# Kernel optimization log

Hardware: AMD Instinct MI355X
Metric: run time of the kernel (lower is better)

## Reference

```python
"""One layer of a hybrid autoregressive decoder trunk, followed by the final RMSNorm.

Sub-layer 1 (Griffin-style gated parallel merge):
    RMSNorm -> ONE combined input projection whose columns are split among
      * native sparse attention (NSA) with 8 query heads, 2 KV groups and three branches
        (compressed blocks, gathered top-k selected blocks, banded sliding window).
        Each branch has its own K/V columns. The branches are combined by per-head
        sigmoid gates.
      * chunked causal gMLP spatial gating: 4 channel groups, each with a 128x128
        lower-triangular position-mixing matrix inside 128-token chunks.
      * two D_MODEL-wide per-channel sigmoid merge gates, one per branch.
    Each branch is projected to D_MODEL, gated, and summed; then ONE output projection
    and a residual add.
Sub-layer 2: RMSNorm -> 4-head cross-attention into 256 memory tokens -> residual add.
Sub-layer 3: RMSNorm -> PEER product-key retrieval over 128^2 single-neuron experts
    (8 heads, top-16) -> residual add.
Final RMSNorm.

Inputs:  x (BATCH, SEQ, D_MODEL), mem (BATCH, 256, D_MODEL), plus weights.
Output:  (BATCH, SEQ, D_MODEL).
No positional encoding is used (NoPE).
"""
import jax, jax.numpy as jnp
from jax import lax
import numpy as np

D_MODEL = 1024
BATCH = 2
SEQ = 8192
DEPTH = 1

MEM_LEN = 256

NSA_HEADS = 8
NSA_HEAD_DIM = 64
NSA_KV_GROUPS = 2
NSA_HEADS_PER_GROUP = NSA_HEADS // NSA_KV_GROUPS
NSA_WIDTH = NSA_HEADS * NSA_HEAD_DIM
KV_WIDTH = NSA_KV_GROUPS * NSA_HEAD_DIM
NSA_GATE_WIDTH = NSA_HEADS * 3
CMP_BLOCK = 32
CMP_STRIDE = 16
CMP_HIDDEN = 256
SLC_BLOCK = 64
SLC_TOPN = 16
WINDOW = 512
Q_BLOCK = 128
FORCE_BONUS = 1e4

GMLP_WIDTH = 512
GMLP_GROUPS = 4
GMLP_GROUP_DIM = GMLP_WIDTH // GMLP_GROUPS
GMLP_CHUNK = 128

N_BRANCHES = 2
IN_SPLITS = (NSA_WIDTH, KV_WIDTH, KV_WIDTH, KV_WIDTH, KV_WIDTH, KV_WIDTH, KV_WIDTH,
             NSA_GATE_WIDTH, GMLP_WIDTH, GMLP_WIDTH, N_BRANCHES * D_MODEL)
IN_PROJ_WIDTH = NSA_WIDTH + 6 * KV_WIDTH + NSA_GATE_WIDTH + 2 * GMLP_WIDTH + N_BRANCHES * D_MODEL

XATTN_HEADS = 4
XATTN_HEAD_DIM = D_MODEL // XATTN_HEADS

PEER_HEADS = 8
PEER_KEYS = 128
PEER_EXPERTS = PEER_KEYS * PEER_KEYS
PEER_QUERY_DIM = 256
PEER_HALF = PEER_QUERY_DIM // 2
PEER_TOPK = 16
PEER_TOKEN_CHUNK = 128

NORM_EPS = 1e-6
NEG_INF = -1e30
TINY = 1e-30


def rms_norm(x, g):
    xf = x.astype(jnp.float32)
    y = xf * lax.rsqrt(jnp.mean(xf * xf, axis=-1, keepdims=True) + NORM_EPS)
    return (y * g.astype(jnp.float32)).astype(x.dtype)


def masked_softmax(s, mask):
    """Softmax over the last axis in float32; fully masked rows give zeros."""
    s = jnp.where(mask, s.astype(jnp.float32), NEG_INF)
    m = jnp.max(s, axis=-1, keepdims=True)
    p = jnp.where(mask, jnp.exp(s - m), 0.0)
    return p / jnp.maximum(jnp.sum(p, axis=-1, keepdims=True), TINY)


def gelu(x):
    return jax.nn.gelu(x, approximate=False)


def compress_tokens(tok, pe, w1, b1, w2):
    """NSA compression: overlapping blocks (length CMP_BLOCK, stride CMP_STRIDE) + intra-block
    position encoding -> 2-layer MLP -> one key/value per block.
    tok (B,S,G,dk) -> (B,Nc,G,dk), block i covers tokens [i*d, i*d+l)."""
    B, S, G, dk = tok.shape
    r = CMP_BLOCK // CMP_STRIDE
    n_chunks = S // CMP_STRIDE
    n_cmp = n_chunks - r + 1
    chunks = tok.reshape(B, n_chunks, CMP_STRIDE, G, dk)
    blocks = jnp.concatenate([chunks[:, j:j + n_cmp] for j in range(r)], axis=2)
    blocks = blocks + pe[None, None, :, None, :]
    flat = blocks.transpose(0, 1, 3, 2, 4).reshape(B, n_cmp, G, CMP_BLOCK * dk)
    return gelu(flat @ w1 + b1) @ w2


def nsa_attention(q, kc, vc, ks, vs, kw, vw, gates,
                  cmp_pe_k, cmp_w1_k, cmp_b1_k, cmp_w2_k,
                  cmp_pe_v, cmp_w1_v, cmp_b1_v, cmp_w2_v):
    """q (B,S,G,R,dk); kc..vw (B,S,G,dk); gates (B,S,G,R,3). Returns (B,S,NSA_WIDTH)."""
    B, S, G, R, dk = q.shape
    scale = dk ** -0.5
    k_cmp = compress_tokens(kc, cmp_pe_k, cmp_w1_k, cmp_b1_k, cmp_w2_k)
    v_cmp = compress_tokens(vc, cmp_pe_v, cmp_w1_v, cmp_b1_v, cmp_w2_v)
    n_cmp = k_cmp.shape[1]
    n_slc = S // SLC_BLOCK
    n_sel = min(SLC_TOPN, n_slc)
    n_qblk = S // Q_BLOCK

    k_blocks = ks.reshape(B, n_slc, SLC_BLOCK, G, dk).transpose(0, 3, 1, 2, 4)
    v_blocks = vs.reshape(B, n_slc, SLC_BLOCK, G, dk).transpose(0, 3, 1, 2, 4)
    pad = ((0, 0), (WINDOW, 0), (0, 0), (0, 0))
    kw_pad = jnp.pad(kw, pad)
    vw_pad = jnp.pad(vw, pad)

    c_start = jnp.arange(n_cmp) * CMP_STRIDE
    j_start = jnp.arange(n_slc) * SLC_BLOCK
    ov = jnp.clip(jnp.minimum(c_start[:, None] + CMP_BLOCK, j_start[None, :] + SLC_BLOCK)
                  - jnp.maximum(c_start[:, None], j_start[None, :]), 0, None)
    overlap = ov.astype(jnp.float32) / CMP_BLOCK
    cmp_end = c_start + CMP_BLOCK - 1
    blk = jnp.arange(n_slc)
    b_ix = jnp.arange(B)[:, None, None, None]
    g_ix = jnp.arange(G)[None, :, None, None]

    def one_block(i):
        q0 = i * Q_BLOCK
        qb = lax.dynamic_slice_in_dim(q, q0, Q_BLOCK, axis=1)
        gb = lax.dynamic_slice_in_dim(gates, q0, Q_BLOCK, axis=1)
        t = q0 + jnp.arange(Q_BLOCK)

        s_c = jnp.einsum('bqgrd,bcgd->bgrqc', qb, k_cmp) * scale
        mask_c = cmp_end[None, :] <= t[:, None]
        p_c = masked_softmax(s_c, mask_c)
        o_c = jnp.einsum('bgrqc,bcgd->bqgrd', p_c.astype(v_cmp.dtype), v_cmp)

        imp = jnp.einsum('bgrqc,cj->bgqj', p_c, overlap)
        allowed = blk[None, :] * SLC_BLOCK <= t[:, None]
        cur = (t // SLC_BLOCK)[:, None]
        forced = (blk[None, :] == 0) | (blk[None, :] == cur) | (blk[None, :] == cur - 1)
        score = jnp.where(forced & allowed, FORCE_BONUS, jnp.where(allowed, imp, NEG_INF))
        top_score, idx = lax.top_k(score, n_sel)
        valid_blk = top_score > 0.5 * NEG_INF

        kb = k_blocks[b_ix, g_ix, idx]
        vb = v_blocks[b_ix, g_ix, idx]
        n_tok = n_sel * SLC_BLOCK
        s_s = jnp.einsum('bqgrd,bgqnkd->bgrqnk', qb, kb) * scale
        tok_pos = idx[..., None] * SLC_BLOCK + jnp.arange(SLC_BLOCK)
        mask_s = valid_blk[..., None] & (tok_pos <= t[None, None, :, None, None])
        p_s = masked_softmax(s_s.reshape(B, G, R, Q_BLOCK, n_tok),
                             mask_s.reshape(B, G, 1, Q_BLOCK, n_tok))
        o_s = jnp.einsum('bgrqm,bgqmd->bqgrd', p_s.astype(vb.dtype),
                         vb.reshape(B, G, Q_BLOCK, n_tok, dk))

        kwb = lax.dynamic_slice_in_dim(kw_pad, q0, Q_BLOCK + WINDOW, axis=1)
        vwb = lax.dynamic_slice_in_dim(vw_pad, q0, Q_BLOCK + WINDOW, axis=1)
        s_pos = q0 - WINDOW + jnp.arange(Q_BLOCK + WINDOW)
        diff = t[:, None] - s_pos[None, :]
        mask_w = (s_pos >= 0)[None, :] & (diff >= 0) & (diff < WINDOW)
        s_w = jnp.einsum('bqgrd,bkgd->bgrqk', qb, kwb) * scale
        p_w = masked_softmax(s_w, mask_w)
        o_w = jnp.einsum('bgrqk,bkgd->bqgrd', p_w.astype(vwb.dtype), vwb)

        return gb[..., 0:1] * o_c + gb[..., 1:2] * o_s + gb[..., 2:3] * o_w

    out = lax.map(one_block, jnp.arange(n_qblk))
    return out.transpose(1, 0, 2, 3, 4, 5).reshape(B, S, G * R * dk)


def chunked_gmlp(u_raw, v_raw, ln_g, ln_b, ws, bs):
    """gMLP spatial gating inside 128-token chunks, causal per chunk.
    u_raw, v_raw (B,S,GMLP_WIDTH); ws (G,C,C); bs (G,C). Returns (B,S,GMLP_WIDTH)."""
    B, S, W = u_raw.shape
    u = gelu(u_raw)
    v = gelu(v_raw).astype(jnp.float32)
    mu = jnp.mean(v, axis=-1, keepdims=True)
    var = jnp.mean(jnp.square(v - mu), axis=-1, keepdims=True)
    v = ((v - mu) * lax.rsqrt(var + NORM_EPS) * ln_g + ln_b).astype(u.dtype)
    v = v.reshape(B, S // GMLP_CHUNK, GMLP_CHUNK, GMLP_GROUPS, GMLP_GROUP_DIM)
    causal = jnp.tril(jnp.ones((GMLP_CHUNK, GMLP_CHUNK), dtype=ws.dtype))
    s = jnp.einsum('gts,bcsgd->bctgd', ws * causal, v) + bs.T[None, None, :, :, None]
    return u * s.reshape(B, S, W)


def memory_cross_attention(hn, mn, w_xq, w_xkv, w_xo):
    """hn (B,S,D), mn (B,M,D) -> (B,S,D); 4 heads, no mask over memory."""
    B, S, D = hn.shape
    M = mn.shape[1]
    q = (hn @ w_xq).reshape(B, S, XATTN_HEADS, XATTN_HEAD_DIM)
    k, v = jnp.split(mn @ w_xkv, 2, axis=-1)
    k = k.reshape(B, M, XATTN_HEADS, XATTN_HEAD_DIM)
    v = v.reshape(B, M, XATTN_HEADS, XATTN_HEAD_DIM)
    s = jnp.einsum('bshd,bmhd->bhsm', q, k) * (XATTN_HEAD_DIM ** -0.5)
    p = jax.nn.softmax(s.astype(jnp.float32), axis=-1).astype(v.dtype)
    o = jnp.einsum('bhsm,bmhd->bshd', p, v).reshape(B, S, D)
    return o @ w_xo


def peer_ffn(hn, w_peer_q, sub_keys, peer_u, peer_v):
    """PEER: 8 heads x product-key top-16 over 128^2 single-neuron experts.
    hn (B,S,D) -> (B,S,D)."""
    B, S, D = hn.shape
    q = (hn @ w_peer_q).reshape(B, S, PEER_HEADS, 2, PEER_HALF)
    sc = jnp.einsum('bshpd,hpkd->bshpk', q, sub_keys).astype(jnp.float32)
    half_s, half_i = lax.top_k(sc, PEER_TOPK)
    cand_s = half_s[..., 0, :, None] + half_s[..., 1, None, :]
    cand_i = half_i[..., 0, :, None] * PEER_KEYS + half_i[..., 1, None, :]
    cand_s = cand_s.reshape(B, S, PEER_HEADS, PEER_TOPK * PEER_TOPK)
    cand_i = cand_i.reshape(B, S, PEER_HEADS, PEER_TOPK * PEER_TOPK)
    best_s, pos = lax.top_k(cand_s, PEER_TOPK)
    expert = jnp.take_along_axis(cand_i, pos, axis=-1)
    gate = jax.nn.softmax(best_s, axis=-1).astype(hn.dtype)

    n_e = PEER_HEADS * PEER_TOPK
    n_chunk = S // PEER_TOKEN_CHUNK
    def to_chunks(a):
        return jnp.moveaxis(a.reshape(B, n_chunk, PEER_TOKEN_CHUNK, *a.shape[2:]), 1, 0)
    xs = to_chunks(hn)
    es = to_chunks(expert.reshape(B, S, n_e))
    gs = to_chunks(gate.reshape(B, S, n_e))

    def one_chunk(args):
        xc, ec, gc = args
        u = peer_u[ec]
        a = gelu(jnp.einsum('btd,bted->bte', xc, u))
        return jnp.einsum('bte,bted->btd', gc * a, peer_v[ec])

    out = lax.map(one_chunk, (xs, es, gs))
    return jnp.moveaxis(out, 0, 1).reshape(B, S, D)


def setup_inputs(seed: int = 0) -> dict:
    key = jax.random.key(seed)
    ks = jax.random.split(key, 32)
    f32 = jnp.float32
    D = D_MODEL
    dk = NSA_HEAD_DIM

    def nrm(k, shape, scale):
        return jax.random.normal(k, shape, f32) * scale

    def gain(k, n):
        return 1.0 + 0.02 * jax.random.normal(k, (n,), f32)

    return {
        "x": nrm(ks[0], (BATCH, SEQ, D), 1.0),
        "mem": nrm(ks[1], (BATCH, MEM_LEN, D), 1.0),
        "g_mix": gain(ks[2], D),
        "w_in": nrm(ks[3], (D, IN_PROJ_WIDTH), D ** -0.5),
        "cmp_pe_k": nrm(ks[4], (CMP_BLOCK, dk), 0.02),
        "cmp_w1_k": nrm(ks[5], (CMP_BLOCK * dk, CMP_HIDDEN), (CMP_BLOCK * dk) ** -0.5),
        "cmp_b1_k": nrm(ks[6], (CMP_HIDDEN,), 0.01),
        "cmp_w2_k": nrm(ks[7], (CMP_HIDDEN, dk), CMP_HIDDEN ** -0.5),
        "cmp_pe_v": nrm(ks[8], (CMP_BLOCK, dk), 0.02),
        "cmp_w1_v": nrm(ks[9], (CMP_BLOCK * dk, CMP_HIDDEN), (CMP_BLOCK * dk) ** -0.5),
        "cmp_b1_v": nrm(ks[10], (CMP_HIDDEN,), 0.01),
        "cmp_w2_v": nrm(ks[11], (CMP_HIDDEN, dk), CMP_HIDDEN ** -0.5),
        "gmlp_ln_g": gain(ks[12], GMLP_WIDTH),
        "gmlp_ln_b": nrm(ks[13], (GMLP_WIDTH,), 0.01),
        "gmlp_ws": nrm(ks[14], (GMLP_GROUPS, GMLP_CHUNK, GMLP_CHUNK), GMLP_CHUNK ** -0.5),
        "gmlp_bs": 1.0 + 0.1 * jax.random.normal(ks[15], (GMLP_GROUPS, GMLP_CHUNK), f32),
        "w_nsa_out": nrm(ks[16], (NSA_WIDTH, D), NSA_WIDTH ** -0.5),
        "w_gmlp_out": nrm(ks[17], (GMLP_WIDTH, D), GMLP_WIDTH ** -0.5),
        "w_mix_out": nrm(ks[18], (D, D), D ** -0.5),
        "g_xattn": gain(ks[19], D),
        "g_mem": gain(ks[20], D),
        "w_xq": nrm(ks[21], (D, D), D ** -0.5),
        "w_xkv": nrm(ks[22], (D, 2 * D), D ** -0.5),
        "w_xo": nrm(ks[23], (D, D), D ** -0.5),
        "g_peer": gain(ks[24], D),
        "w_peer_q": nrm(ks[25], (D, PEER_HEADS * PEER_QUERY_DIM), D ** -0.5),
        "peer_sub_keys": nrm(ks[26], (PEER_HEADS, 2, PEER_KEYS, PEER_HALF), PEER_HALF ** -0.5),
        "peer_u": nrm(ks[27], (PEER_EXPERTS, D), D ** -0.5),
        "peer_v": nrm(ks[28], (PEER_EXPERTS, D), (PEER_HEADS * PEER_TOPK) ** -0.5),
        "g_final": gain(ks[29], D),
    }


def reference(x, mem, g_mix, w_in,
              cmp_pe_k, cmp_w1_k, cmp_b1_k, cmp_w2_k,
              cmp_pe_v, cmp_w1_v, cmp_b1_v, cmp_w2_v,
              gmlp_ln_g, gmlp_ln_b, gmlp_ws, gmlp_bs,
              w_nsa_out, w_gmlp_out, w_mix_out,
              g_xattn, g_mem, w_xq, w_xkv, w_xo,
              g_peer, w_peer_q, peer_sub_keys, peer_u, peer_v,
              g_final):
    B, S, D = x.shape
    G, R, dk = NSA_KV_GROUPS, NSA_HEADS_PER_GROUP, NSA_HEAD_DIM
    split_points = [int(p) for p in np.cumsum(IN_SPLITS)[:-1]]
    h = x
    for _ in range(DEPTH):
        hn = rms_norm(h, g_mix)
        proj = hn @ w_in
        (q, kc, vc, ks_, vs_, kw, vw, nsa_gate_raw,
         u_raw, v_raw, merge_raw) = jnp.split(proj, split_points, axis=-1)
        q = q.reshape(B, S, G, R, dk)
        kc, vc, ks_, vs_, kw, vw = [a.reshape(B, S, G, dk) for a in (kc, vc, ks_, vs_, kw, vw)]
        nsa_gates = jax.nn.sigmoid(nsa_gate_raw).reshape(B, S, G, R, 3)
        o_nsa = nsa_attention(q, kc, vc, ks_, vs_, kw, vw, nsa_gates,
                              cmp_pe_k, cmp_w1_k, cmp_b1_k, cmp_w2_k,
                              cmp_pe_v, cmp_w1_v, cmp_b1_v, cmp_w2_v)
        o_gmlp = chunked_gmlp(u_raw, v_raw, gmlp_ln_g, gmlp_ln_b, gmlp_ws, gmlp_bs)
        mg = jax.nn.sigmoid(merge_raw).reshape(B, S, N_BRANCHES, D)
        y = mg[:, :, 0] * (o_nsa @ w_nsa_out) + mg[:, :, 1] * (o_gmlp @ w_gmlp_out)
        h = h + y @ w_mix_out
        h = h + memory_cross_attention(rms_norm(h, g_xattn), rms_norm(mem, g_mem),
                                       w_xq, w_xkv, w_xo)
        h = h + peer_ffn(rms_norm(h, g_peer), w_peer_q, peer_sub_keys, peer_u, peer_v)
    return rms_norm(h, g_final)
```

## Files before the change

### kernel.hip

```cpp
#include <hip/hip_runtime.h>
#include <cstdio>
#include <cstdint>

typedef unsigned short bf16_t;
typedef short bf16x8 __attribute__((ext_vector_type(8)));
typedef float f32x4 __attribute__((ext_vector_type(4)));
#define DEVI __device__ __forceinline__

constexpr int NTHREADS = 512;
constexpr int LDS_BYTES = 140 * 1024;

constexpr size_t O_BAR  = 0;
constexpr size_t O_WIN  = 16384;
constexpr size_t O_W1K  = O_WIN  + 4480ull * 1024 * 2;
constexpr size_t O_W1V  = O_W1K  + 256ull * 2048 * 2;
constexpr size_t O_WNSA = O_W1V  + 256ull * 2048 * 2;
constexpr size_t O_WGM  = O_WNSA + 1024ull * 512 * 2;
constexpr size_t O_WMIX = O_WGM  + 1024ull * 512 * 2;
constexpr size_t O_WXQ  = O_WMIX + 1024ull * 1024 * 2;
constexpr size_t O_WXKV = O_WXQ  + 1024ull * 1024 * 2;
constexpr size_t O_WXO  = O_WXKV + 2048ull * 1024 * 2;
constexpr size_t O_WPQ  = O_WXO  + 1024ull * 1024 * 2;
constexpr size_t O_B1   = O_WPQ  + 2048ull * 1024 * 2;
constexpr size_t O_VXT  = O_B1   + 2048;
constexpr size_t O_SUBK = O_VXT  + 8ull * 256 * 256 * 2;
constexpr size_t O_PSC  = O_SUBK + 16ull * 128 * 128 * 2;
constexpr size_t O_HN   = O_PSC  + 2ull * 16384 * 4;
constexpr size_t O_MN   = O_HN   + 16384ull * 1024 * 2;
constexpr size_t O_KVX  = O_MN   + 512ull * 1024 * 2;
constexpr size_t O_GATES= O_KVX  + 512ull * 2048 * 2;
constexpr size_t O_HID  = O_GATES+ 16384ull * 24 * 4;
constexpr size_t O_CMP  = O_HID  + 2ull * 2048 * 256 * 4;
constexpr size_t O_Q    = O_CMP  + 2ull * 4 * 512 * 64 * 4;
constexpr size_t O_KV6  = O_Q    + 16384ull * 512 * 2;
constexpr size_t O_U    = O_KV6  + 6ull * 16384 * 128 * 2;
constexpr size_t O_VG   = O_U    + 16384ull * 512 * 2;
constexpr size_t O_MG   = O_VG   + 16384ull * 512 * 2;
constexpr size_t O_ONSA = O_MG   + 16384ull * 2048 * 2;
constexpr size_t O_OGM  = O_ONSA + 16384ull * 512 * 2;
constexpr size_t O_END  = O_OGM  + 16384ull * 512 * 2;
constexpr size_t O_Y    = O_Q;
constexpr size_t O_QX   = O_U;
constexpr size_t O_OX   = O_ONSA;
constexpr size_t O_QP   = O_MG;
constexpr size_t O_HS   = O_Q;
constexpr size_t O_HI   = O_Q + 16384ull * 256 * 4;
constexpr size_t O_EX   = O_U;
static_assert(O_END <= 256ull * 1024 * 1024, "workspace too large");

struct Params {
    const float *x, *mem, *g_mix, *w_in, *pe_k, *w1_k, *b1_k, *w2_k, *pe_v, *w1_v, *b1_v, *w2_v, *ln_g, *ln_b, *gws, *gbs,
        *w_nsa_out, *w_gmlp_out, *w_mix_out, *g_xattn, *g_mem, *w_xq, *w_xkv, *w_xo, *g_peer, *w_peer_q, *sub_keys, *peer_u, *peer_v, *g_final;
    float* out;
    unsigned char* ws;
};

DEVI bf16_t f2bf(float f) { unsigned u = __float_as_uint(f); u += 0x7fffu + ((u >> 16) & 1u); return (bf16_t)(u >> 16); }
DEVI float bf2f(bf16_t h) { return __uint_as_float(((unsigned)h) << 16); }
DEVI float tof(float v) { return v; }
DEVI float tof(bf16_t v) { return bf2f(v); }
DEVI float wave_sum(float v) { for (int o = 32; o > 0; o >>= 1) v += __shfl_xor(v, o); return v; }
DEVI float wave_max(float v) { for (int o = 32; o > 0; o >>= 1) v = fmaxf(v, __shfl_xor(v, o)); return v; }
DEVI float gelu_f(float x) { return 0.5f * x * (1.0f + erff(x * 0.70710678118654752f)); }
DEVI float sigmoid_f(float x) { return 1.0f / (1.0f + expf(-x)); }
DEVI void wave_argmax(float& v, int& idx) {
    for (int o = 32; o > 0; o >>= 1) {
        const float ov = __shfl_xor(v, o); const int oi = __shfl_xor(idx, o);
        const bool take = (ov > v) || (ov == v && oi < idx);
        v = take ? ov : v; idx = take ? oi : idx;
    }
}
typedef unsigned u32x4 __attribute__((ext_vector_type(4)));
DEVI unsigned cvt_pk_bf16(float lo, float hi) { unsigned r; asm("v_cvt_pk_bf16_f32 %0, %1, %2" : "=v"(r) : "v"(lo), "v"(hi)); return r; }
DEVI bf16x8 pack8(const float (&p)[8]) { u32x4 u; u.x = cvt_pk_bf16(p[0], p[1]); u.y = cvt_pk_bf16(p[2], p[3]); u.z = cvt_pk_bf16(p[4], p[5]); u.w = cvt_pk_bf16(p[6], p[7]); return __builtin_bit_cast(bf16x8, u); }
DEVI void lds_fence() { asm volatile("s_waitcnt lgkmcnt(0)" ::: "memory"); }
DEVI void load8(const float* p, float (&f)[8]) { const float4 a = *(const float4*)p, b = *(const float4*)(p + 4); f[0]=a.x; f[1]=a.y; f[2]=a.z; f[3]=a.w; f[4]=b.x; f[5]=b.y; f[6]=b.z; f[7]=b.w; }
DEVI void load8(const bf16_t* p, float (&f)[8]) { const uint4 a = *(const uint4*)p;
    f[0] = __uint_as_float(a.x << 16); f[1] = __uint_as_float(a.x & 0xffff0000u); f[2] = __uint_as_float(a.y << 16); f[3] = __uint_as_float(a.y & 0xffff0000u);
    f[4] = __uint_as_float(a.z << 16); f[5] = __uint_as_float(a.z & 0xffff0000u); f[6] = __uint_as_float(a.w << 16); f[7] = __uint_as_float(a.w & 0xffff0000u); }

template <class CMap>
DEVI void transpose_tile(const float* src, int srcN, bf16_t* dst, int K, int tl, CMap cmap, float* tile) {
    const int nkt = K / 64, kt = tl % nkt, nt = tl / nkt, k0 = kt * 64, n0 = nt * 64;
    const int tx = threadIdx.x & 63, ty = threadIdx.x >> 6;
    const int sc = cmap(n0 + tx);
#pragma unroll
    for (int i = 0; i < 8; ++i) { const int k = k0 + ty + 8 * i; tile[(ty + 8 * i) * 65 + tx] = sc >= 0 ? src[(size_t)k * srcN + sc] : 0.f; }
    __syncthreads();
#pragma unroll
    for (int i = 0; i < 8; ++i) { const int n = n0 + ty + 8 * i; dst[(size_t)n * K + k0 + tx] = f2bf(tile[tx * 65 + ty + 8 * i]); }
    __syncthreads();
}
struct IdMap { DEVI int operator()(int n) const { return n; } };
struct WinMap { DEVI int operator()(int n) const { return n < 1280 ? n : (n < 4352 ? n + 24 : (n < 4376 ? n - 4352 + 1280 : -1)); } };

DEVI void rmsnorm_row_bf16(const float* xrow, const float* g, bf16_t* dst, int lane) {
    float4 v[4]; float ss = 0.f;
#pragma unroll
    for (int i = 0; i < 4; ++i) { v[i] = ((const float4*)xrow)[lane + 64 * i]; ss += v[i].x * v[i].x + v[i].y * v[i].y + v[i].z * v[i].z + v[i].w * v[i].w; }
    ss = wave_sum(ss);
    const float r = rsqrtf(ss * (1.0f / 1024.0f) + 1e-6f);
#pragma unroll
    for (int i = 0; i < 4; ++i) {
        const float4 gg = ((const float4*)g)[lane + 64 * i];
        uint2 w; w.x = (unsigned)f2bf(v[i].x * r * gg.x) | ((unsigned)f2bf(v[i].y * r * gg.y) << 16); w.y = (unsigned)f2bf(v[i].z * r * gg.z) | ((unsigned)f2bf(v[i].w * r * gg.w) << 16);
        ((uint2*)dst)[lane + 64 * i] = w;
    }
}

constexpr int G_LD = 72;
template <class AF>
DEVI void gemm_tile(f32x4 (&acc)[4][2], AF af, int m0, const bf16_t* Bt, int ldb, int K, bf16_t* As, bf16_t* Bs) {
    const int tid = threadIdx.x, lane = tid & 63, wave = tid >> 6, wm = wave >> 2, wn = wave & 3;
    const int r0 = tid >> 3, kc = (tid & 7) * 8;
    uint4 ra0, ra1, rb0, rb1;
    ra0 = *(const uint4*)af(m0 + r0, kc); ra1 = *(const uint4*)af(m0 + r0 + 64, kc);
    rb0 = *(const uint4*)(Bt + (size_t)r0 * ldb + kc); rb1 = *(const uint4*)(Bt + (size_t)(r0 + 64) * ldb + kc);
    for (int k0 = 0; k0 < K; k0 += 64) {
        __syncthreads();
        *(uint4*)(As + r0 * G_LD + kc) = ra0; *(uint4*)(As + (r0 + 64) * G_LD + kc) = ra1;
        *(uint4*)(Bs + r0 * G_LD + kc) = rb0; *(uint4*)(Bs + (r0 + 64) * G_LD + kc) = rb1;
        __syncthreads();
        if (k0 + 64 < K) {
            const int kn = k0 + 64 + kc;
            ra0 = *(const uint4*)af(m0 + r0, kn); ra1 = *(const uint4*)af(m0 + r0 + 64, kn);
            rb0 = *(const uint4*)(Bt + (size_t)r0 * ldb + kn); rb1 = *(const uint4*)(Bt + (size_t)(r0 + 64) * ldb + kn);
        }
#pragma unroll
        for (int ks = 0; ks < 2; ++ks) {
            bf16x8 af_[4], bf_[2];
#pragma unroll
            for (int i = 0; i < 4; ++i) af_[i] = *(const bf16x8*)(As + (wm * 64 + i * 16 + (lane & 15)) * G_LD + ks * 32 + (lane >> 4) * 8);
#pragma unroll
            for (int j = 0; j < 2; ++j) bf_[j] = *(const bf16x8*)(Bs + (wn * 32 + j * 16 + (lane & 15)) * G_LD + ks * 32 + (lane >> 4) * 8);
#pragma unroll
            for (int i = 0; i < 4; ++i)
#pragma unroll
                for (int j = 0; j < 2; ++j) acc[i][j] = __builtin_amdgcn_mfma_f32_16x16x32_bf16(bf_[j], af_[i], acc[i][j], 0, 0, 0);
        }
    }
}
struct RowMajorA { const bf16_t* A; int lda; DEVI const bf16_t* operator()(int row, int k) const { return A + (size_t)row * lda + k; } };
struct CmpA { const bf16_t* KC; int koff;
    DEVI const bf16_t* operator()(int row, int k_) const { const int k = k_ + koff; const int rr = row < 2044 ? row : 2043; const int b = rr / 1022, rem = rr - b * 1022, c = rem >> 1, g = rem & 1;
        return KC + ((size_t)(b * 8192 + 16 * c + (k >> 6)) * 128 + g * 64 + (k & 63)); } };

template <class AF, class Epi>
DEVI void gemm_run(AF af, const bf16_t* Bt, int K, int MT, int NT, Epi epi, unsigned char* smem, int bid, int nb) {
    bf16_t* As = (bf16_t*)smem; bf16_t* Bs = As + 128 * G_LD;
    const int lane = threadIdx.x & 63, wave = threadIdx.x >> 6, wm = wave >> 2, wn = wave & 3;
    for (int t = bid; t < MT * NT; t += nb) {
        const int mt = t / NT, nt = t % NT;
        f32x4 acc[4][2];
#pragma unroll
        for (int i = 0; i < 4; ++i)
#pragma unroll
            for (int j = 0; j < 2; ++j) acc[i][j] = (f32x4){0.f, 0.f, 0.f, 0.f};
        gemm_tile(acc, af, mt * 128, Bt + (size_t)nt * 128 * K, K, K, As, Bs);
#pragma unroll
        for (int i = 0; i < 4; ++i)
#pragma unroll
            for (int j = 0; j < 2; ++j) epi(mt * 128 + wm * 64 + i * 16 + (lane & 15), nt * 128 + wn * 32 + j * 16 + (lane >> 4) * 4, acc[i][j]);
    }
}
DEVI void store_bf16x4(bf16_t* p, float a, float b, float c, float d) { uint2 w; w.x = (unsigned)f2bf(a) | ((unsigned)f2bf(b) << 16); w.y = (unsigned)f2bf(c) | ((unsigned)f2bf(d) << 16); *(uint2*)p = w; }

template <int DH, int R, int NCH, bool PSUM, typename KT, class RowF>
DEVI void attend(const float* qs, float* pl, float* psum, const KT* Kb, const KT* Vb, size_t stride, RowF rowf, float (&o)[R][DH / 64], int lane) {
    float m[R], l[R];
#pragma unroll
    for (int r = 0; r < R; ++r) { m[r] = -1e30f; l[r] = 0.f; }
#pragma unroll 1
    for (int i = 0; i < NCH; ++i) {
        bool valid; const long row = rowf(i, lane, valid);
        if (__ballot(valid) == 0ull) continue;
        const KT* kp = Kb + (size_t)row * stride;
        float a[R];
#pragma unroll
        for (int r = 0; r < R; ++r) a[r] = 0.f;
#pragma unroll 2
        for (int d0 = 0; d0 < DH; d0 += 8) {
            float kf[8]; load8(kp + d0, kf);
#pragma unroll
            for (int r = 0; r < R; ++r) {
                const float4 q0 = *(const float4*)(qs + r * DH + d0), q1 = *(const float4*)(qs + r * DH + d0 + 4);
                a[r] += kf[0] * q0.x + kf[1] * q0.y + kf[2] * q0.z + kf[3] * q0.w + kf[4] * q1.x + kf[5] * q1.y + kf[6] * q1.z + kf[7] * q1.w;
            }
        }
#pragma unroll
        for (int r = 0; r < R; ++r) {
            const float sv = valid ? a[r] : -1e30f;
            const float mn = fmaxf(m[r], wave_max(sv));
            const float pe = valid ? expf(sv - mn) : 0.f;
            l[r] = l[r] * expf(m[r] - mn) + wave_sum(pe);
            m[r] = mn;
        }
    }
    float inv[R];
#pragma unroll
    for (int r = 0; r < R; ++r) inv[r] = 1.0f / fmaxf(l[r], 1e-30f);
#pragma unroll 1
    for (int i = 0; i < NCH; ++i) {
        bool valid; const long row = rowf(i, lane, valid);
        const bool any = __ballot(valid) != 0ull;
        float a[R];
#pragma unroll
        for (int r = 0; r < R; ++r) a[r] = 0.f;
        if (any) {
            const KT* kp = Kb + (size_t)row * stride;
#pragma unroll 2
            for (int d0 = 0; d0 < DH; d0 += 8) {
                float kf[8]; load8(kp + d0, kf);
#pragma unroll
                for (int r = 0; r < R; ++r) {
                    const float4 q0 = *(const float4*)(qs + r * DH + d0), q1 = *(const float4*)(qs + r * DH + d0 + 4);
                    a[r] += kf[0] * q0.x + kf[1] * q0.y + kf[2] * q0.z + kf[3] * q0.w + kf[4] * q1.x + kf[5] * q1.y + kf[6] * q1.z + kf[7] * q1.w;
                }
            }
        }
        float ps = 0.f;
#pragma unroll
        for (int r = 0; r < R; ++r) { const float pv = valid ? expf(a[r] - m[r]) * inv[r] : 0.f; pl[r * 64 + lane] = pv; ps += pv; }
        if (PSUM) psum[i * 64 + lane] = ps;
        lds_fence();
        if (any) {
#pragma unroll 2
            for (int key = 0; key < 64; ++key) {
                bool dummy; const long vrow = rowf(i, key, dummy);
                const KT* vp = Vb + (size_t)vrow * stride;
                float pr[R];
#pragma unroll
                for (int r = 0; r < R; ++r) pr[r] = pl[r * 64 + key];
#pragma unroll
                for (int j = 0; j < DH / 64; ++j) { const float v = tof(vp[lane + 64 * j]);
#pragma unroll
                    for (int r = 0; r < R; ++r) o[r][j] += pr[r] * v; }
            }
        }
        lds_fence();
    }
}


DEVI int nsa_koff(int t, int d) { return ((((t >> 5) * 4 + (((t >> 2) & 1) * 2 + (d >> 5))) * 64) + ((((t & 31) >> 3) << 2) | (t & 3)) + 16 * ((d >> 3) & 3)) * 8 + (d & 7); }
DEVI int nsa_voff(int t, int d) { return ((((t >> 5) * 4 + (d >> 4)) * 64) + (d & 15) + 16 * ((t & 31) >> 3)) * 8 + (t & 7); }
DEVI int xat_koff(int m, int d) { return ((((m >> 5) * 16 + ((m >> 2) & 1) * 8 + (d >> 5)) * 64) + ((((m & 31) >> 3) << 2) | (m & 3)) + 16 * ((d >> 3) & 3)) * 8 + (d & 7); }
DEVI int xat_voff(int m, int d) { return ((((m >> 5) * 16 + (d >> 4)) * 64) + (d & 15) + 16 * ((m & 31) >> 3)) * 8 + (m & 7); }
DEVI int pk_koff(int k, int d) { return ((((k >> 4) * 4 + (d >> 5)) * 64) + (k & 15) + 16 * ((d >> 3) & 3)) * 8 + (d & 7); }
DEVI void nsa_load_kf(bf16x8 (&ka)[4], const bf16_t* Kp, int ch, int lane) {
#pragma unroll
    for (int f = 0; f < 4; ++f) ka[f] = *(const bf16x8*)(Kp + ((ch * 4 + f) * 64 + lane) * 8);
}
DEVI void nsa_load_k(bf16x8 (&ka)[4], const bf16_t* Kp, int stride, int kb, int rk, int dh) {
    const int o0 = (kb + rk) * stride + dh, o1 = o0 + 4 * stride;
    ka[0] = *(const bf16x8*)(Kp + o0); ka[1] = *(const bf16x8*)(Kp + o0 + 32); ka[2] = *(const bf16x8*)(Kp + o1); ka[3] = *(const bf16x8*)(Kp + o1 + 32);
}
DEVI void nsa_load_v(bf16x8 (&va)[4], const bf16_t* Vp, int vstride, int kb8, int lr) {
    const int o = lr * vstride + kb8;
#pragma unroll
    for (int dt = 0; dt < 4; ++dt) va[dt] = *(const bf16x8*)(Vp + o + dt * 16 * vstride);
}
DEVI void nsa_load_vb(bf16x8 (&va)[4], const bf16_t* Vp, int kb8, int lr) {
    const int o = ((kb8 >> 6) * 64 + lr) * 64 + (kb8 & 63);
#pragma unroll
    for (int dt = 0; dt < 4; ++dt) va[dt] = *(const bf16x8*)(Vp + o + dt * 16 * 64);
}
DEVI void nsa_scores(const bf16x8 (&ka)[4], const bf16x8 (&qf)[2], float (&sv)[8]) {
    f32x4 s0 = {0.f, 0.f, 0.f, 0.f}, s1 = {0.f, 0.f, 0.f, 0.f};
    s0 = __builtin_amdgcn_mfma_f32_16x16x32_bf16(ka[0], qf[0], s0, 0, 0, 0); s1 = __builtin_amdgcn_mfma_f32_16x16x32_bf16(ka[2], qf[0], s1, 0, 0, 0);
    s0 = __builtin_amdgcn_mfma_f32_16x16x32_bf16(ka[1], qf[1], s0, 0, 0, 0); s1 = __builtin_amdgcn_mfma_f32_16x16x32_bf16(ka[3], qf[1], s1, 0, 0, 0);
    sv[0] = s0[0]; sv[1] = s0[1]; sv[2] = s0[2]; sv[3] = s0[3]; sv[4] = s1[0]; sv[5] = s1[1]; sv[6] = s1[2]; sv[7] = s1[3];
}
struct NsaSt { float m, l; f32x4 o[4]; };
struct NsaBuf { bf16x8 ka[4]; bf16x8 va[4]; };
DEVI void nsa_init(NsaSt& st) { st.m = -1e20f; st.l = 0.f;
#pragma unroll
    for (int dt = 0; dt < 4; ++dt) st.o[dt] = (f32x4){0.f, 0.f, 0.f, 0.f}; }
template <bool PV>
DEVI void nsa_chunk(NsaSt& st, float (&sv)[8], int pos0, int lo, int hi, const bf16x8 (&va)[4]) {
    float cm = -1e30f;
#pragma unroll
    for (int j = 0; j < 8; ++j) { const bool ok = (pos0 + j >= lo) && (pos0 + j <= hi); sv[j] = ok ? sv[j] : -1e30f; cm = fmaxf(cm, sv[j]); }
    cm = fmaxf(cm, __shfl_xor(cm, 16)); cm = fmaxf(cm, __shfl_xor(cm, 32));
    if (__any(cm > st.m)) {
        const float mn = fmaxf(st.m, cm), sc = __builtin_amdgcn_exp2f(st.m - mn);
        st.l *= sc;
        if (PV) {
#pragma unroll
            for (int dt = 0; dt < 4; ++dt) st.o[dt] *= sc;
        }
        st.m = mn;
    }
    float p[8]; float ps = 0.f;
#pragma unroll
    for (int j = 0; j < 8; ++j) { p[j] = __builtin_amdgcn_exp2f(sv[j] - st.m); ps += p[j]; }
    st.l += ps;
    if (PV) {
        const bf16x8 pb = pack8(p);
#pragma unroll
        for (int dt = 0; dt < 4; ++dt) st.o[dt] = __builtin_amdgcn_mfma_f32_16x16x32_bf16(va[dt], pb, st.o[dt], 0, 0, 0);
    }
}
DEVI void nsa_fold(f32x4 (&comb)[4], NsaSt& st, float gate) {
    float l = st.l; l += __shfl_xor(l, 16); l += __shfl_xor(l, 32);
    const float w = gate / fmaxf(l, 1e-30f);
#pragma unroll
    for (int dt = 0; dt < 4; ++dt) comb[dt] += st.o[dt] * w;
}
template <class LD, class CP>
DEVI void nsa_stream(int n, LD ld, CP cp) {
    NsaBuf A, B, C;
    if (n > 0) ld(A, 0);
    if (n > 1) ld(B, 1);
#pragma unroll 1
    for (int i = 0; i < n; i += 3) {
        if (i + 2 < n) ld(C, i + 2);
        cp(A, i);
        if (i + 1 < n) { if (i + 3 < n) ld(A, i + 3); cp(B, i + 1); }
        if (i + 2 < n) { if (i + 4 < n) ld(B, i + 4); cp(C, i + 2); }
    }
}
template <class LD, class CP>
DEVI void nsa_stream2(int n, LD ld, CP cp) {
    NsaBuf A, B;
    if (n > 0) ld(A, 0);
#pragma unroll 1
    for (int i = 0; i < n; i += 2) {
        if (i + 1 < n) ld(B, i + 1);
        cp(A, i);
        if (i + 1 < n) { if (i + 2 < n) ld(A, i + 2); cp(B, i + 1); }
    }
}

#define XB_TMO      128
#define XB_XCNT(j)  (256  + 64 * (j))
#define XB_XSUB(j)  (1280 + 64 * (j))
#define XB_XGEN(j)  (2304 + 64 * (j))
#define XB_TOP      3328
#define XB_TOPGEN   3392
#define XCD_BAR_WORDS 3456
#define XB_SPIN_CAP (1u << 22)
#define LAS __attribute__((address_space(3)))
DEVI unsigned xb_ld(unsigned* p)              { return __hip_atomic_load(p, __ATOMIC_RELAXED, __HIP_MEMORY_SCOPE_AGENT); }
DEVI unsigned xb_add(unsigned* p, unsigned v) { return __hip_atomic_fetch_add(p, v, __ATOMIC_RELAXED, __HIP_MEMORY_SCOPE_AGENT); }
DEVI unsigned xb_xcc_id() { return (unsigned)__builtin_amdgcn_s_getreg((3 << 11) | 20) & 0xFu; }
#define XB_SPIN(cond, bar) do { unsigned _sp = 0; while (cond) { __builtin_amdgcn_s_sleep(1); \
    if ((++_sp & 255u) == 0u) { if (xb_ld(&(bar)[XB_TMO])) break; if (_sp > XB_SPIN_CAP) { atomicAdd(&(bar)[XB_TMO], 1u); break; } } } } while (0)
struct XcdBarrier { unsigned* bar; unsigned x; volatile LAS unsigned* st; };
DEVI XcdBarrier xcd_barrier_post(unsigned* bar, volatile LAS unsigned* st) {
    XcdBarrier b; b.bar = bar; b.x = xb_xcc_id(); b.st = st;
    if (threadIdx.x == 0) (void)xb_add(&bar[XB_XCNT(b.x)], 1u);
    return b;
}
DEVI void xcd_barrier_complete(unsigned* bar, unsigned x, unsigned& nloc, unsigned& nx) {
    const unsigned G = gridDim.x * gridDim.y * gridDim.z;
    unsigned sum, cnt, mine, sp = 0u;
    for (;;) {
        sum = 0u; cnt = 0u; mine = 0u;
#pragma unroll
        for (unsigned j = 0; j < 16; ++j) { const unsigned c = xb_ld(&bar[XB_XCNT(j)]); sum += c; cnt += (c > 0u) ? 1u : 0u; mine = (j == x) ? c : mine; }
        if (sum == G) break;
        __builtin_amdgcn_s_sleep(1);
        if ((++sp & 255u) == 0u) { if (xb_ld(&bar[XB_TMO])) break; if (sp > XB_SPIN_CAP) { atomicAdd(&bar[XB_TMO], 1u); break; } }
    }
    nloc = mine > 0u ? mine : 1u; nx = cnt > 0u ? cnt : 1u;
}
DEVI void xcd_barrier(const XcdBarrier& b) {
    asm volatile("s_waitcnt vmcnt(0)" ::: "memory");
    __syncthreads();
    if (threadIdx.x == 0) {
        unsigned* bar = b.bar;
        __builtin_amdgcn_s_waitcnt(0);
        unsigned nloc = b.st[0], nx = b.st[1];
        if (nloc == 0u) { xcd_barrier_complete(bar, b.x, nloc, nx); b.st[0] = nloc; b.st[1] = nx; }
        const unsigned old = xb_add(&bar[XB_XSUB(b.x)], 1u);
        const unsigned gen = old / nloc;
        if (old + 1u == (gen + 1u) * nloc) {
            __builtin_amdgcn_fence(__ATOMIC_RELEASE, "agent");
            asm volatile("s_waitcnt vmcnt(0)" ::: "memory");
            const unsigned og = xb_add(&bar[XB_TOP], 1u);
            const unsigned tg = og / nx;
            if (og + 1u == (tg + 1u) * nx) xb_add(&bar[XB_TOPGEN], 1u);
            else XB_SPIN(xb_ld(&bar[XB_TOPGEN]) == tg, bar);
            __builtin_amdgcn_fence(__ATOMIC_ACQUIRE, "agent");
            xb_add(&bar[XB_XGEN(b.x)], 1u);
            asm volatile("s_waitcnt vmcnt(0)" ::: "memory");
        } else {
            XB_SPIN(xb_ld(&bar[XB_XGEN(b.x)]) == gen, bar);
            __builtin_amdgcn_fence(__ATOMIC_ACQUIRE, "agent");
            asm volatile("s_waitcnt vmcnt(0)" ::: "memory");
        }
    }
    __syncthreads();
}

__global__ void __launch_bounds__(NTHREADS) fwd_mega(Params p) {
    extern __shared__ __attribute__((aligned(16))) unsigned char smem[];
    {
        volatile LAS unsigned* st0 = (volatile LAS unsigned*)(smem + LDS_BYTES - 16);
        if (threadIdx.x < 4) st0[threadIdx.x] = 0u;
        __syncthreads();
    }
    const XcdBarrier xb = xcd_barrier_post((unsigned*)(p.ws + O_BAR), (volatile LAS unsigned*)(smem + LDS_BYTES - 16));
    const int bid = blockIdx.x, nb = gridDim.x, tid = threadIdx.x, lane = tid & 63, wave = tid >> 6;
    unsigned char* ws = p.ws;
    bf16_t* WIN = (bf16_t*)(ws + O_WIN); bf16_t* W1K = (bf16_t*)(ws + O_W1K); bf16_t* W1V = (bf16_t*)(ws + O_W1V);
    bf16_t* WNSA = (bf16_t*)(ws + O_WNSA); bf16_t* WGM = (bf16_t*)(ws + O_WGM); bf16_t* WMIX = (bf16_t*)(ws + O_WMIX);
    bf16_t* WXQ = (bf16_t*)(ws + O_WXQ); bf16_t* WXKV = (bf16_t*)(ws + O_WXKV); bf16_t* WXO = (bf16_t*)(ws + O_WXO); bf16_t* WPQ = (bf16_t*)(ws + O_WPQ);
    float* B1F = (float*)(ws + O_B1);
    bf16_t* HN = (bf16_t*)(ws + O_HN); bf16_t* MN = (bf16_t*)(ws + O_MN); bf16_t* KVX = (bf16_t*)(ws + O_KVX);
    float* GATES = (float*)(ws + O_GATES); float* HID = (float*)(ws + O_HID); float* CMP = (float*)(ws + O_CMP);
    bf16_t* Q = (bf16_t*)(ws + O_Q); bf16_t* KV6 = (bf16_t*)(ws + O_KV6); bf16_t* U = (bf16_t*)(ws + O_U); bf16_t* VG = (bf16_t*)(ws + O_VG);
    bf16_t* MG = (bf16_t*)(ws + O_MG); bf16_t* ONSA = (bf16_t*)(ws + O_ONSA); bf16_t* OGM = (bf16_t*)(ws + O_OGM);
    bf16_t* Y = (bf16_t*)(ws + O_Y); bf16_t* QX = (bf16_t*)(ws + O_QX); bf16_t* OX = (bf16_t*)(ws + O_OX); bf16_t* QP = (bf16_t*)(ws + O_QP);
    float* HS = (float*)(ws + O_HS); int* HI = (int*)(ws + O_HI);
    bf16_t* VXT = (bf16_t*)(ws + O_VXT); bf16_t* SUBK = (bf16_t*)(ws + O_SUBK);
    bf16_t* KCB = (bf16_t*)(ws + O_CMP); bf16_t* VCT = KCB + 4 * 512 * 64;
    unsigned char* PU8 = ws + O_U; unsigned char* PV8 = ws + O_U + 16384ull * 1024;
    float* PSC = (float*)(ws + O_PSC);
    float* OUT = p.out;

    {
        float* tile = (float*)smem;
        for (int j = bid; j < 3424; j += nb) {
            int t = j;
            if (t < 1120) { transpose_tile(p.w_in, 4376, WIN, 1024, t, WinMap(), tile); continue; } t -= 1120;
            if (t < 128) { transpose_tile(p.w1_k, 256, W1K, 2048, t, IdMap(), tile); continue; } t -= 128;
            if (t < 128) { transpose_tile(p.w1_v, 256, W1V, 2048, t, IdMap(), tile); continue; } t -= 128;
            if (t < 128) { transpose_tile(p.w_nsa_out, 1024, WNSA, 512, t, IdMap(), tile); continue; } t -= 128;
            if (t < 128) { transpose_tile(p.w_gmlp_out, 1024, WGM, 512, t, IdMap(), tile); continue; } t -= 128;
            if (t < 256) { transpose_tile(p.w_mix_out, 1024, WMIX, 1024, t, IdMap(), tile); continue; } t -= 256;
            if (t < 256) { transpose_tile(p.w_xq, 1024, WXQ, 1024, t, IdMap(), tile); continue; } t -= 256;
            if (t < 512) { transpose_tile(p.w_xkv, 2048, WXKV, 1024, t, IdMap(), tile); continue; } t -= 512;
            if (t < 256) { transpose_tile(p.w_xo, 1024, WXO, 1024, t, IdMap(), tile); continue; } t -= 256;
            transpose_tile(p.w_peer_q, 2048, WPQ, 1024, t, IdMap(), tile);
        }
        for (int r = bid * 8 + wave; r < 16384 + 512; r += nb * 8) {
            if (r < 16384) rmsnorm_row_bf16(p.x + (size_t)r * 1024, p.g_mix, HN + (size_t)r * 1024, lane);
            else rmsnorm_row_bf16(p.mem + (size_t)(r - 16384) * 1024, p.g_mem, MN + (size_t)(r - 16384) * 1024, lane);
        }
        for (int i = bid * NTHREADS + tid; i < 16 * 128 * 128; i += nb * NTHREADS) SUBK[(i & ~16383) + pk_koff((i >> 7) & 127, i & 127)] = f2bf(p.sub_keys[i]);
        if (bid == nb - 1) {
            const int kv = tid >> 8, n = tid & 255;
            const float* pe = kv ? p.pe_v : p.pe_k; const float* w1 = kv ? p.w1_v : p.w1_k; const float* b1 = kv ? p.b1_v : p.b1_k;
            float a = b1[n];
            for (int k = 0; k < 2048; ++k) a += pe[k] * w1[(size_t)k * 256 + n];
            B1F[kv * 256 + n] = a;
        }
    }
    xcd_barrier(xb);

    {
        auto epi = [&](int r, int c, const f32x4& v) {
            if (c < 512) { const float qs_ = 0.125f * 1.4426950408889634f; store_bf16x4(Q + (size_t)r * 512 + c, v[0] * qs_, v[1] * qs_, v[2] * qs_, v[3] * qs_); }
            else if (c < 1280) { const int w = (c - 512) >> 7, cc = (c - 512) & 127;
                if (w == 3 || w == 5) { const int b_ = r >> 13, t_ = r & 8191, g_ = cc >> 6, d_ = cc & 63;
                    bf16_t* vt = KV6 + (size_t)w * 16384 * 128 + (size_t)(b_ * 2 + g_) * 8192 * 64 + nsa_voff(t_, d_);
                    vt[0] = f2bf(v[0]); vt[8] = f2bf(v[1]); vt[16] = f2bf(v[2]); vt[24] = f2bf(v[3]); }
                else if (w == 2 || w == 4) { const int b_ = r >> 13, t_ = r & 8191, g_ = cc >> 6, d_ = cc & 63;
                    store_bf16x4(KV6 + (size_t)w * 16384 * 128 + (size_t)(b_ * 2 + g_) * 8192 * 64 + nsa_koff(t_, d_), v[0], v[1], v[2], v[3]); }
                else store_bf16x4(KV6 + ((size_t)w * 16384 + r) * 128 + cc, v[0], v[1], v[2], v[3]); }
            else if (c < 1792) store_bf16x4(U + (size_t)r * 512 + (c - 1280), gelu_f(v[0]), gelu_f(v[1]), gelu_f(v[2]), gelu_f(v[3]));
            else if (c < 2304) store_bf16x4(VG + (size_t)r * 512 + (c - 1792), gelu_f(v[0]), gelu_f(v[1]), gelu_f(v[2]), gelu_f(v[3]));
            else if (c < 4352) store_bf16x4(MG + (size_t)r * 2048 + (c - 2304), sigmoid_f(v[0]), sigmoid_f(v[1]), sigmoid_f(v[2]), sigmoid_f(v[3]));
            else if (c < 4376) { float* gp = GATES + (size_t)r * 24 + (c - 4352); gp[0] = sigmoid_f(v[0]); gp[1] = sigmoid_f(v[1]); gp[2] = sigmoid_f(v[2]); gp[3] = sigmoid_f(v[3]); }
        };
        gemm_run(RowMajorA{HN, 1024}, WIN, 1024, 128, 35, epi, smem, bid, nb);
        auto epi2 = [&](int r, int c, const f32x4& v) {
            const int b_ = r >> 8, m_ = r & 255;
            if (c < 1024) { const int h_ = c >> 8, d_ = c & 255; store_bf16x4(KVX + (size_t)(b_ * 4 + h_) * 65536 + xat_koff(m_, d_), v[0], v[1], v[2], v[3]); }
            else { const int hd = c - 1024, h_ = hd >> 8, d_ = hd & 255;
                bf16_t* vt = VXT + (size_t)(b_ * 4 + h_) * 65536 + xat_voff(m_, d_);
                vt[0] = f2bf(v[0]); vt[8] = f2bf(v[1]); vt[16] = f2bf(v[2]); vt[24] = f2bf(v[3]); } };
        gemm_run(RowMajorA{MN, 1024}, WXKV, 1024, 4, 16, epi2, smem, bid, nb);
        for (int i = bid * NTHREADS + tid; i < 2 * 2048 * 256 / 4; i += nb * NTHREADS) ((float4*)HID)[i] = make_float4(0.f, 0.f, 0.f, 0.f);
    }
    xcd_barrier(xb);

    {
        for (int task = bid; task < 256; task += nb) {
            if (task < 128) {
                const int kv = task >> 6, t = task & 63, mt = t >> 2, nt = (t >> 1) & 1, kh = t & 1;
                bf16_t* As = (bf16_t*)smem; bf16_t* Bs = As + 128 * G_LD;
                const int wm = wave >> 2, wn = wave & 3;
                f32x4 acc[4][2];
#pragma unroll
                for (int i = 0; i < 4; ++i)
#pragma unroll
                    for (int j = 0; j < 2; ++j) acc[i][j] = (f32x4){0.f, 0.f, 0.f, 0.f};
                gemm_tile(acc, CmpA{KV6 + (size_t)kv * 16384 * 128, kh * 1024}, mt * 128, (kv ? W1V : W1K) + (size_t)nt * 128 * 2048 + kh * 1024, 2048, 1024, As, Bs);
#pragma unroll
                for (int i = 0; i < 4; ++i)
#pragma unroll
                    for (int j = 0; j < 2; ++j) {
                        const int r = mt * 128 + wm * 64 + i * 16 + (lane & 15), c = nt * 128 + wn * 32 + j * 16 + (lane >> 4) * 4;
                        if (r < 2044) { float* hp = HID + ((size_t)kv * 2048 + r) * 256 + c;
                            unsafeAtomicAdd(hp, acc[i][j][0]); unsafeAtomicAdd(hp + 1, acc[i][j][1]); unsafeAtomicAdd(hp + 2, acc[i][j][2]); unsafeAtomicAdd(hp + 3, acc[i][j][3]); }
                    }
                __syncthreads();
            } else {
                const int ch = task - 128;
                const size_t row0 = (size_t)ch * 128;
                constexpr int VLD = 136;
                bf16_t* VT = (bf16_t*)smem;
                float* st = (float*)(smem + 512 * VLD * 2);
                for (int r = wave * 16; r < wave * 16 + 16; ++r) {
                    float f[8]; load8(VG + (row0 + r) * 512 + lane * 8, f);
                    float s1 = 0.f;
#pragma unroll
                    for (int e = 0; e < 8; ++e) s1 += f[e];
                    s1 = wave_sum(s1); const float mu = s1 * (1.0f / 512.0f);
                    float s2 = 0.f;
#pragma unroll
                    for (int e = 0; e < 8; ++e) s2 += (f[e] - mu) * (f[e] - mu);
                    s2 = wave_sum(s2);
                    if (lane == 0) { st[r * 2] = mu; st[r * 2 + 1] = rsqrtf(s2 * (1.0f / 512.0f) + 1e-6f); }
                }
                __syncthreads();
                {
                    const int s_ = tid & 127; const float mu = st[s_ * 2], rs = st[s_ * 2 + 1];
#pragma unroll 1
                    for (int i = 0; i < 16; ++i) {
                        const int d0 = ((tid >> 7) + 4 * i) * 8;
                        float f[8]; load8(VG + (row0 + s_) * 512 + d0, f);
#pragma unroll
                        for (int e = 0; e < 8; ++e) VT[(d0 + e) * VLD + s_] = f2bf((f[e] - mu) * rs * p.ln_g[d0 + e] + p.ln_b[d0 + e]);
                    }
                }
                __syncthreads();
                {
                    const int tl = wave * 16 + (lane & 15), hq = lane >> 4, kmax = (wave * 16 + 15) >> 5;
                    for (int g = 0; g < 4; ++g) {
                        bf16x8 wf[4];
#pragma unroll
                        for (int ks = 0; ks < 4; ++ks) {
                            if (ks <= kmax) {
                                const float* wp = p.gws + (size_t)g * 16384 + tl * 128 + ks * 32 + 8 * hq;
                                float f[8]; load8(wp, f);
#pragma unroll
                                for (int e = 0; e < 8; ++e) f[e] = (ks * 32 + 8 * hq + e <= tl) ? f[e] : 0.f;
                                wf[ks] = pack8(f);
                            }
                        }
                        const float bsv = p.gbs[g * 128 + tl];
#pragma unroll 2
                        for (int dt = 0; dt < 8; ++dt) {
                            f32x4 a = {0.f, 0.f, 0.f, 0.f};
                            const bf16_t* vp = VT + (g * 128 + dt * 16 + (lane & 15)) * VLD + 8 * hq;
#pragma unroll
                            for (int ks = 0; ks < 4; ++ks) if (ks <= kmax) a = __builtin_amdgcn_mfma_f32_16x16x32_bf16(*(const bf16x8*)(vp + ks * 32), wf[ks], a, 0, 0, 0);
                            const size_t o = (row0 + tl) * 512 + g * 128 + dt * 16 + 4 * hq;
                            const uint2 uw = *(const uint2*)(U + o);
                            store_bf16x4(OGM + o, __uint_as_float(uw.x << 16) * (a[0] + bsv), __uint_as_float(uw.x & 0xffff0000u) * (a[1] + bsv),
                                         __uint_as_float(uw.y << 16) * (a[2] + bsv), __uint_as_float(uw.y & 0xffff0000u) * (a[3] + bsv));
                        }
                    }
                }
                __syncthreads();
            }
        }
    }
    xcd_barrier(xb);

    {
        float* gl = (float*)smem + wave * 256;
        for (int task = bid * 8 + wave; task < 2 * 2044; task += nb * 8) {
            const int kv = task >= 2044 ? 1 : 0, r = task - kv * 2044;
            const float* hp = HID + ((size_t)kv * 2048 + r) * 256; const float* bb = B1F + kv * 256;
#pragma unroll
            for (int i = 0; i < 4; ++i) gl[lane + 64 * i] = gelu_f(hp[lane + 64 * i] + bb[lane + 64 * i]);
            lds_fence();
            const float* w2 = kv ? p.w2_v : p.w2_k;
            float a = 0.f;
#pragma unroll 8
            for (int j = 0; j < 256; ++j) a += gl[j] * w2[j * 64 + lane];
            const int b = r / 1022, rr = r - b * 1022, c = rr >> 1, g = rr & 1, n = lane;
            if (kv == 0) KCB[(size_t)(b * 2 + g) * 512 * 64 + nsa_koff(c, n)] = f2bf(a); else VCT[(size_t)(b * 2 + g) * 512 * 64 + nsa_voff(c, n)] = f2bf(a);
            lds_fence();
        }
        if (bid == 0 && tid < 256) { const int bg = tid >> 6, n = tid & 63; KCB[(size_t)bg * 512 * 64 + nsa_koff(511, n)] = 0; VCT[(size_t)bg * 512 * 64 + nsa_voff(511, n)] = 0; }
    }
    xcd_barrier(xb);

    {
        float* impL = (float*)smem + wave * 1024;
        int* sidxL = (int*)(impL + 512);
        const bf16_t* KS = KV6 + 2ull * 16384 * 128; const bf16_t* VST = KV6 + 3ull * 16384 * 128;
        const bf16_t* KW = KV6 + 4ull * 16384 * 128; const bf16_t* VWT = KV6 + 5ull * 16384 * 128;
        const int c = lane & 15, h = lane >> 4, tokc = c >> 2, headc = c & 3;
        const int rk = 8 * (c >> 2) + (c & 3), dh = 8 * h;
      for (int pass = 0; pass < 2; ++pass) {
        for (int task = bid * 8 + wave; task < 8192; task += nb * 8) {
            const int bg = task >> 11, q4 = task & 2047, b = bg >> 1, g = bg & 1, t0 = q4 * 4;
            const int tcol = t0 + tokc; const size_t bt0 = (size_t)b * 8192 + t0;
            bf16x8 qf[2];
            { const bf16_t* qp = Q + (bt0 + tokc) * 512 + g * 256 + headc * 64 + dh; qf[0] = *(const bf16x8*)qp; qf[1] = *(const bf16x8*)(qp + 32); }
            const float* gp = GATES + (bt0 + tokc) * 24 + (g * 4 + headc) * 3;
            const float gate0 = gp[0], gate1 = gp[1], gate2 = gp[2];
            f32x4 comb[4];
#pragma unroll
            for (int dt = 0; dt < 4; ++dt) comb[dt] = (f32x4){0.f, 0.f, 0.f, 0.f};
            if (pass == 1) {
            {
                const int ncvc = tcol >= 31 ? ((tcol - 31) >> 4) + 1 : 0;
                const int ncvmax = (t0 + 3) >= 31 ? ((t0 + 3 - 31) >> 4) + 1 : 0;
                const int nch = (ncvmax + 31) >> 5;
                const bf16_t* Kc = KCB + (size_t)bg * 512 * 64; const bf16_t* Vc = VCT + (size_t)bg * 64 * 512;
                NsaSt st; nsa_init(st);
                {
                    auto ld = [&](NsaBuf& bf, int i) { nsa_load_kf(bf.ka, Kc, i, lane); };
                    auto cp = [&](NsaBuf& bf, int i) { float sv[8]; nsa_scores(bf.ka, qf, sv); nsa_chunk<false>(st, sv, i * 32 + dh, 0, ncvc - 1, bf.va); };
                    nsa_stream2(nch, ld, cp);
                }
                float l = st.l; l += __shfl_xor(l, 16); l += __shfl_xor(l, 32);
                const float inv = 1.0f / fmaxf(l, 1e-30f), mfin = st.m;
                *(float4*)(impL + lane * 8) = make_float4(0.f, 0.f, 0.f, 0.f); *(float4*)(impL + lane * 8 + 4) = make_float4(0.f, 0.f, 0.f, 0.f);
                lds_fence();
                f32x4 oc[4];
#pragma unroll
                for (int dt = 0; dt < 4; ++dt) oc[dt] = (f32x4){0.f, 0.f, 0.f, 0.f};
                float carry = 0.f;
                {
                    auto ld = [&](NsaBuf& bf, int i) { nsa_load_kf(bf.ka, Kc, i, lane); nsa_load_kf(bf.va, Vc, i, lane); };
                    auto cp = [&](NsaBuf& bf, int ch) {
                        float sv[8]; nsa_scores(bf.ka, qf, sv);
                        float p[8];
#pragma unroll
                        for (int j = 0; j < 8; ++j) p[j] = (ch * 32 + dh + j < ncvc) ? __builtin_amdgcn_exp2f(sv[j] - mfin) * inv : 0.f;
                        const float up = __shfl(p[7], (lane + 48) & 63);
                        const float prev7 = (h >= 1) ? up : carry; carry = up;
                        float i0 = p[0] + p[1] + p[2] + 0.5f * p[3] + 0.5f * prev7, i1 = p[4] + p[5] + p[6] + 0.5f * p[7] + 0.5f * p[3];
                        i0 += __shfl_xor(i0, 1); i0 += __shfl_xor(i0, 2); i1 += __shfl_xor(i1, 1); i1 += __shfl_xor(i1, 2);
                        if (headc == 0) { impL[tokc * 128 + 8 * ch + 2 * h] = i0; impL[tokc * 128 + 8 * ch + 2 * h + 1] = i1; }
                        const bf16x8 pb = pack8(p);
#pragma unroll
                        for (int dt = 0; dt < 4; ++dt) oc[dt] = __builtin_amdgcn_mfma_f32_16x16x32_bf16(bf.va[dt], pb, oc[dt], 0, 0, 0);
                    };
                    nsa_stream2(nch, ld, cp);
                }
#pragma unroll
                for (int dt = 0; dt < 4; ++dt) comb[dt] += oc[dt] * gate0;
            }
            lds_fence();
            int nblk;
            {
                const int tok = lane >> 4, sub = lane & 15, cur = t0 >> 6;
                float sc[8];
#pragma unroll
                for (int e = 0; e < 8; ++e) { const int j = sub + 16 * e; const float imp = impL[tok * 128 + j];
                    const bool al = j <= cur, fo = (j == 0) || (j == cur) || (j == cur - 1);
                    sc[e] = (fo && al) ? 1e4f : (al ? imp : -1e30f); }
                float myv = -1e30f; int myi = 0;
#pragma unroll 1
                for (int it = 0; it < 16; ++it) {
                    float bv = sc[0]; int bi = sub;
#pragma unroll
                    for (int e = 1; e < 8; ++e) if (sc[e] > bv) { bv = sc[e]; bi = sub + 16 * e; }
#pragma unroll
                    for (int o = 1; o < 16; o <<= 1) { const float ov = __shfl_xor(bv, o); const int oi = __shfl_xor(bi, o);
                        const bool take = (ov > bv) || (ov == bv && oi < bi); bv = take ? ov : bv; bi = take ? oi : bi; }
                    if (sub == it) { myv = bv; myi = bi; }
#pragma unroll
                    for (int e = 0; e < 8; ++e) if (bi == sub + 16 * e) sc[e] = -INFINITY;
                }
                const bool forced = myv > 5e3f;
                const bool keep = (myv > -0.5e30f) && !(forced && tok > 0);
                const unsigned long long bal = __ballot(keep);
                const int pos = __popcll(bal & ((1ull << lane) - 1ull));
                lds_fence();
                if (keep) sidxL[pos] = ((forced ? 7 : tok) << 16) | myi;
                nblk = __popcll(bal);
            }
            lds_fence();
            {
                NsaSt st; nsa_init(st);
                const bf16_t* Kp = KS + (size_t)bg * 8192 * 64; const bf16_t* Vp = VST + (size_t)bg * 8192 * 64;
                auto ld = [&](NsaBuf& bf, int i) { const int e = __builtin_amdgcn_readfirstlane(sidxL[i >> 1]); const int kb = (e & 0xffff) * 64 + (i & 1) * 32;
                    nsa_load_kf(bf.ka, Kp, kb >> 5, lane); nsa_load_kf(bf.va, Vp, kb >> 5, lane); };
                auto cp = [&](NsaBuf& bf, int i) { const int e = __builtin_amdgcn_readfirstlane(sidxL[i >> 1]); const int kb = (e & 0xffff) * 64 + (i & 1) * 32, ow = e >> 16;
                    const int hi = (ow == 7 || ow == tokc) ? tcol : -1;
                    float sv[8]; nsa_scores(bf.ka, qf, sv); nsa_chunk<true>(st, sv, kb + dh, 0, hi, bf.va); };
                nsa_stream(2 * nblk, ld, cp);
                nsa_fold(comb, st, gate1);
            }
            {
                const bf16_t* op = ONSA + (bt0 + tokc) * 512 + g * 256 + headc * 64 + 4 * h;
#pragma unroll
                for (int dt = 0; dt < 4; ++dt) { const uint2 w = *(const uint2*)(op + dt * 16);
                    comb[dt][0] += __uint_as_float(w.x << 16); comb[dt][1] += __uint_as_float(w.x & 0xffff0000u); comb[dt][2] += __uint_as_float(w.y << 16); comb[dt][3] += __uint_as_float(w.y & 0xffff0000u); }
            }
            } else {
            {
                NsaSt st; nsa_init(st);
                const bf16_t* Kp = KW + (size_t)bg * 8192 * 64; const bf16_t* Vp = VWT + (size_t)bg * 8192 * 64;
                const int kbf = (t0 > 511 ? t0 - 511 : 0) & ~31, kbl = (t0 + 3) & ~31;
                const int lo = tcol > 511 ? tcol - 511 : 0;
                auto ld = [&](NsaBuf& bf, int i) { const int kb = kbf + i * 32; nsa_load_kf(bf.ka, Kp, kb >> 5, lane); nsa_load_kf(bf.va, Vp, kb >> 5, lane); };
                auto cp = [&](NsaBuf& bf, int i) { const int kb = kbf + i * 32; float sv[8]; nsa_scores(bf.ka, qf, sv); nsa_chunk<true>(st, sv, kb + dh, lo, tcol, bf.va); };
                nsa_stream2(((kbl - kbf) >> 5) + 1, ld, cp);
                nsa_fold(comb, st, gate2);
            }
            }
            {
                bf16_t* op = ONSA + (bt0 + tokc) * 512 + g * 256 + headc * 64 + 4 * h;
#pragma unroll
                for (int dt = 0; dt < 4; ++dt) store_bf16x4(op + dt * 16, comb[dt][0], comb[dt][1], comb[dt][2], comb[dt][3]);
            }
            lds_fence();
        }
        if (pass == 0) xcd_barrier(xb);
      }
    }
    xcd_barrier(xb);

    {
        bf16_t* As = (bf16_t*)smem; bf16_t* Bs = As + 128 * G_LD;
        const int wm = wave >> 2, wn = wave & 3;
        for (int tl = bid; tl < 128 * 8; tl += nb) {
            const int mt = tl >> 3, nt = tl & 7;
            f32x4 a1[4][2], a2[4][2];
#pragma unroll
            for (int i = 0; i < 4; ++i)
#pragma unroll
                for (int j = 0; j < 2; ++j) { a1[i][j] = (f32x4){0.f, 0.f, 0.f, 0.f}; a2[i][j] = (f32x4){0.f, 0.f, 0.f, 0.f}; }
            gemm_tile(a1, RowMajorA{ONSA, 512}, mt * 128, WNSA + (size_t)nt * 128 * 512, 512, 512, As, Bs);
            gemm_tile(a2, RowMajorA{OGM, 512}, mt * 128, WGM + (size_t)nt * 128 * 512, 512, 512, As, Bs);
#pragma unroll
            for (int i = 0; i < 4; ++i)
#pragma unroll
                for (int j = 0; j < 2; ++j) {
                    const int r = mt * 128 + wm * 64 + i * 16 + (lane & 15), c = nt * 128 + wn * 32 + j * 16 + (lane >> 4) * 4;
                    float m0[8], m1[8];
                    const uint2 w0 = *(const uint2*)(MG + (size_t)r * 2048 + c), w1 = *(const uint2*)(MG + (size_t)r * 2048 + 1024 + c);
                    m0[0] = __uint_as_float(w0.x << 16); m0[1] = __uint_as_float(w0.x & 0xffff0000u); m0[2] = __uint_as_float(w0.y << 16); m0[3] = __uint_as_float(w0.y & 0xffff0000u);
                    m1[0] = __uint_as_float(w1.x << 16); m1[1] = __uint_as_float(w1.x & 0xffff0000u); m1[2] = __uint_as_float(w1.y << 16); m1[3] = __uint_as_float(w1.y & 0xffff0000u);
                    store_bf16x4(Y + (size_t)r * 1024 + c, m0[0] * a1[i][j][0] + m1[0] * a2[i][j][0], m0[1] * a1[i][j][1] + m1[1] * a2[i][j][1],
                                 m0[2] * a1[i][j][2] + m1[2] * a2[i][j][2], m0[3] * a1[i][j][3] + m1[3] * a2[i][j][3]);
                }
        }
    }
    xcd_barrier(xb);

    {
        auto epi = [&](int r, int c, const f32x4& v) { const float4 xv = *(const float4*)(p.x + (size_t)r * 1024 + c);
            *(float4*)(OUT + (size_t)r * 1024 + c) = make_float4(xv.x + v[0], xv.y + v[1], xv.z + v[2], xv.w + v[3]); };
        gemm_run(RowMajorA{Y, 1024}, WMIX, 1024, 128, 8, epi, smem, bid, nb);
    }
    xcd_barrier(xb);

    for (int r = bid * 8 + wave; r < 16384; r += nb * 8) rmsnorm_row_bf16(OUT + (size_t)r * 1024, p.g_xattn, HN + (size_t)r * 1024, lane);
    xcd_barrier(xb);

    {
        auto epi = [&](int r, int c, const f32x4& v) { store_bf16x4(QX + (size_t)r * 1024 + c, v[0] * 0.0625f, v[1] * 0.0625f, v[2] * 0.0625f, v[3] * 0.0625f); };
        gemm_run(RowMajorA{HN, 1024}, WXQ, 1024, 128, 8, epi, smem, bid, nb);
    }
    xcd_barrier(xb);

    {
        const int c = lane & 15, hg = lane >> 4, rk = 8 * (c >> 2) + (c & 3);
        for (int task = bid * 8 + wave; task < 4096; task += nb * 8) {
            const int h = task & 3, tgrp = task >> 2, b = tgrp >> 9; const size_t bt0 = (size_t)tgrp * 16;
            bf16x8 qf[8];
#pragma unroll
            for (int ks = 0; ks < 8; ++ks) qf[ks] = *(const bf16x8*)(QX + (bt0 + c) * 1024 + h * 256 + ks * 32 + 8 * hg);
            const bf16_t* Kp = KVX + (size_t)(b * 4 + h) * 65536; const bf16_t* Vp = VXT + (size_t)(b * 4 + h) * 65536;
            float m = -1e30f, l = 0.f; f32x4 o[16];
#pragma unroll
            for (int dt = 0; dt < 16; ++dt) o[dt] = (f32x4){0.f, 0.f, 0.f, 0.f};
#pragma unroll 1
            for (int ch = 0; ch < 8; ++ch) {
                const int kb = ch * 32;
                const bf16_t* k0 = Kp + ((ch * 16) * 64 + lane) * 8; const bf16_t* k1 = k0 + 8 * 64 * 8;
                f32x4 s0 = {0.f, 0.f, 0.f, 0.f}, s1 = {0.f, 0.f, 0.f, 0.f};
#pragma unroll
                for (int ks = 0; ks < 8; ++ks) {
                    const bf16x8 a0 = *(const bf16x8*)(k0 + ks * 512), a1 = *(const bf16x8*)(k1 + ks * 512);
                    s0 = __builtin_amdgcn_mfma_f32_16x16x32_bf16(a0, qf[ks], s0, 0, 0, 0); s1 = __builtin_amdgcn_mfma_f32_16x16x32_bf16(a1, qf[ks], s1, 0, 0, 0);
                }
                float sv[8] = {s0[0], s0[1], s0[2], s0[3], s1[0], s1[1], s1[2], s1[3]};
                float cm = sv[0];
#pragma unroll
                for (int j = 1; j < 8; ++j) cm = fmaxf(cm, sv[j]);
                cm = fmaxf(cm, __shfl_xor(cm, 16)); cm = fmaxf(cm, __shfl_xor(cm, 32));
                if (__any(cm > m)) { const float mn = fmaxf(m, cm), sc = __expf(m - mn); l *= sc;
#pragma unroll
                    for (int dt = 0; dt < 16; ++dt) o[dt] *= sc;
                    m = mn; }
                float p[8]; float ps = 0.f;
#pragma unroll
                for (int j = 0; j < 8; ++j) { p[j] = __expf(sv[j] - m); ps += p[j]; }
                l += ps;
                const bf16x8 pb = pack8(p);
#pragma unroll
                for (int dt = 0; dt < 16; ++dt) { const bf16x8 va = *(const bf16x8*)(Vp + ((ch * 16 + dt) * 64 + lane) * 8);
                    o[dt] = __builtin_amdgcn_mfma_f32_16x16x32_bf16(va, pb, o[dt], 0, 0, 0); }
            }
            l += __shfl_xor(l, 16); l += __shfl_xor(l, 32);
            const float inv = 1.0f / l;
            bf16_t* op = OX + (bt0 + c) * 1024 + h * 256 + 4 * hg;
#pragma unroll
            for (int dt = 0; dt < 16; ++dt) store_bf16x4(op + dt * 16, o[dt][0] * inv, o[dt][1] * inv, o[dt][2] * inv, o[dt][3] * inv);
        }
    }
    xcd_barrier(xb);

    {
        auto epi = [&](int r, int c, const f32x4& v) { float4* hp = (float4*)(OUT + (size_t)r * 1024 + c); const float4 hv = *hp;
            *hp = make_float4(hv.x + v[0], hv.y + v[1], hv.z + v[2], hv.w + v[3]); };
        gemm_run(RowMajorA{OX, 1024}, WXO, 1024, 128, 8, epi, smem, bid, nb);
    }
    xcd_barrier(xb);

    for (int r = bid * 8 + wave; r < 16384; r += nb * 8) rmsnorm_row_bf16(OUT + (size_t)r * 1024, p.g_peer, HN + (size_t)r * 1024, lane);
    {
        for (int row = bid * 8 + wave; row < 32768; row += nb * 8) {
            const bool isv = row >= 16384; const int rr = isv ? row - 16384 : row;
            const float* src = (isv ? p.peer_v : p.peer_u) + (size_t)rr * 1024 + lane * 16;
            float f[16];
#pragma unroll
            for (int i = 0; i < 4; ++i) { const float4 a = *(const float4*)(src + 4 * i); f[4 * i] = a.x; f[4 * i + 1] = a.y; f[4 * i + 2] = a.z; f[4 * i + 3] = a.w; }
            float am = 0.f;
#pragma unroll
            for (int i = 0; i < 16; ++i) am = fmaxf(am, fabsf(f[i]));
            am = wave_max(am);
            int ex = 0; (void)frexpf(am, &ex);
            if (am == 0.f) ex = 8;
            const float sc = ldexpf(1.0f, 8 - ex);
            uint4 w; unsigned* wp = (unsigned*)&w;
#pragma unroll
            for (int i = 0; i < 4; ++i) { int t = 0; t = __builtin_amdgcn_cvt_pk_fp8_f32(f[4 * i] * sc, f[4 * i + 1] * sc, t, false); t = __builtin_amdgcn_cvt_pk_fp8_f32(f[4 * i + 2] * sc, f[4 * i + 3] * sc, t, true); wp[i] = (unsigned)t; }
            *(uint4*)((isv ? PV8 : PU8) + (size_t)rr * 1024 + lane * 16) = w;
            if (lane == 0) PSC[row] = ldexpf(1.0f, ex - 8);
        }
    }
    xcd_barrier(xb);

    {
        auto epi = [&](int r, int c, const f32x4& v) { store_bf16x4(QP + (size_t)r * 2048 + c, v[0], v[1], v[2], v[3]); };
        gemm_run(RowMajorA{HN, 1024}, WPQ, 1024, 128, 16, epi, smem, bid, nb);
    }
    xcd_barrier(xb);

    {
        const int c = lane & 15, hg = lane >> 4;
        for (int task = bid * 8 + wave; task < 16384; task += nb * 8) {
            const int hp = task & 15, tgrp = task >> 4; const size_t bt0 = (size_t)tgrp * 16;
            bf16x8 qf[4];
#pragma unroll
            for (int ks = 0; ks < 4; ++ks) qf[ks] = *(const bf16x8*)(QP + (bt0 + c) * 2048 + hp * 128 + ks * 32 + 8 * hg);
            const bf16_t* Kp = SUBK + (size_t)hp * 16384 + lane * 8;
            float sc[32];
#pragma unroll
            for (int kt = 0; kt < 8; ++kt) {
                f32x4 a = {0.f, 0.f, 0.f, 0.f};
#pragma unroll
                for (int ks = 0; ks < 4; ++ks) a = __builtin_amdgcn_mfma_f32_16x16x32_bf16(*(const bf16x8*)(Kp + (kt * 4 + ks) * 512), qf[ks], a, 0, 0, 0);
                sc[kt * 4 + 0] = a[0]; sc[kt * 4 + 1] = a[1]; sc[kt * 4 + 2] = a[2]; sc[kt * 4 + 3] = a[3];
            }
            float* hsp = HS + (bt0 + c) * 256 + hp * 16; int* hip_ = HI + (bt0 + c) * 256 + hp * 16;
#pragma unroll 1
            for (int it = 0; it < 16; ++it) {
                float bv = sc[0]; int be = 0;
#pragma unroll
                for (int e = 1; e < 32; ++e) if (sc[e] > bv) { bv = sc[e]; be = e; }
                int key = (be >> 2) * 16 + 4 * hg + (be & 3);
#pragma unroll
                for (int o = 16; o < 64; o <<= 1) { const float ov = __shfl_xor(bv, o); const int ok = __shfl_xor(key, o);
                    const bool take = (ov > bv) || (ov == bv && ok < key); bv = take ? ov : bv; key = take ? ok : key; }
                if (hg == 0) { hsp[it] = bv; hip_[it] = key; }
                const int ew = (((key >> 2) & 3) == hg) ? ((key >> 4) * 4 + (key & 3)) : -1;
#pragma unroll
                for (int e = 0; e < 32; ++e) if (e == ew) sc[e] = -INFINITY;
            }
        }
    }
    xcd_barrier(xb);

    {
        int* exl = (int*)smem + wave * 256; float* gtl = (float*)(exl + 128);
        for (int tok = bid * 8 + wave; tok < 16384; tok += nb * 8) {
#pragma unroll 1
            for (int hh = 0; hh < 2; ++hh) {
                const int head = hh * 4 + (lane >> 4), i = lane & 15, gb = lane & 48;
                const float* s0p = HS + (size_t)tok * 256 + (2 * head) * 16;
                const float s0i = s0p[i], s1m = s0p[16 + i];
                int pj = 0; float myv = 0.f; int myf = 0;
#pragma unroll 1
                for (int it = 0; it < 16; ++it) {
                    const float s1v = __shfl(s1m, gb + (pj & 15));
                    float bv = pj < 16 ? s0i + s1v : -INFINITY; int bf = i * 16 + pj;
#pragma unroll
                    for (int o = 1; o < 16; o <<= 1) { const float ov = __shfl_xor(bv, o); const int of = __shfl_xor(bf, o);
                        const bool take = (ov > bv) || (ov == bv && of < bf); bv = take ? ov : bv; bf = take ? of : bf; }
                    if (i == it) { myv = bv; myf = bf; }
                    if ((bf >> 4) == i) ++pj;
                }
                const float vmax = __shfl(myv, gb);
                const float e = expf(myv - vmax);
                float se = e;
#pragma unroll
                for (int o = 1; o < 16; o <<= 1) se += __shfl_xor(se, o);
                const int* i0p = HI + (size_t)tok * 256 + (2 * head) * 16;
                exl[head * 16 + i] = i0p[myf >> 4] * 128 + i0p[16 + (myf & 15)];
                gtl[head * 16 + i] = e / se;
            }
            lds_fence();
            float xv[16];
            { float t0_[8], t1_[8]; load8(HN + (size_t)tok * 1024 + lane * 16, t0_); load8(HN + (size_t)tok * 1024 + lane * 16 + 8, t1_);
#pragma unroll
              for (int i = 0; i < 8; ++i) { xv[i] = t0_[i]; xv[8 + i] = t1_[i]; } }
#pragma unroll 1
            for (int e0 = 0; e0 < 128; e0 += 16) {
                uint4 ur[16];
#pragma unroll
                for (int q = 0; q < 16; ++q) ur[q] = *(const uint4*)(PU8 + (size_t)exl[e0 + q] * 1024 + lane * 16);
                float d[16];
#pragma unroll
                for (int q = 0; q < 16; ++q) {
                    const unsigned* wp = (const unsigned*)&ur[q]; float a = 0.f;
#pragma unroll
                    for (int i = 0; i < 4; ++i) { const auto lo = __builtin_amdgcn_cvt_pk_f32_fp8((int)wp[i], false); const auto hi = __builtin_amdgcn_cvt_pk_f32_fp8((int)wp[i], true);
                        a += lo[0] * xv[4 * i] + lo[1] * xv[4 * i + 1] + hi[0] * xv[4 * i + 2] + hi[1] * xv[4 * i + 3]; }
                    d[q] = a;
                }
                {
                    const bool u5 = lane & 32, u4 = lane & 16, u3 = lane & 8, u2 = lane & 4;
                    float e8[8], e4[4], e2[2], e1;
#pragma unroll
                    for (int q = 0; q < 8; ++q) { const float keep = u5 ? d[q + 8] : d[q], send = u5 ? d[q] : d[q + 8]; e8[q] = keep + __shfl_xor(send, 32); }
#pragma unroll
                    for (int q = 0; q < 4; ++q) { const float keep = u4 ? e8[q + 4] : e8[q], send = u4 ? e8[q] : e8[q + 4]; e4[q] = keep + __shfl_xor(send, 16); }
#pragma unroll
                    for (int q = 0; q < 2; ++q) { const float keep = u3 ? e4[q + 2] : e4[q], send = u3 ? e4[q] : e4[q + 2]; e2[q] = keep + __shfl_xor(send, 8); }
                    { const float keep = u2 ? e2[1] : e2[0], send = u2 ? e2[0] : e2[1]; e1 = keep + __shfl_xor(send, 4); }
                    e1 += __shfl_xor(e1, 2); e1 += __shfl_xor(e1, 1);
                    if ((lane & 3) == 0) { const int q = ((lane >> 5) & 1) * 8 + ((lane >> 4) & 1) * 4 + ((lane >> 3) & 1) * 2 + ((lane >> 2) & 1);
                        const int ex_ = exl[e0 + q];
                        gtl[e0 + q] = gtl[e0 + q] * gelu_f(e1 * PSC[ex_]) * PSC[16384 + ex_]; }
                }
            }
            lds_fence();
            float ac[16];
#pragma unroll
            for (int i = 0; i < 16; ++i) ac[i] = 0.f;
#pragma unroll 1
            for (int e0 = 0; e0 < 128; e0 += 16) {
                uint4 vr[16];
#pragma unroll
                for (int q = 0; q < 16; ++q) vr[q] = *(const uint4*)(PV8 + (size_t)exl[e0 + q] * 1024 + lane * 16);
#pragma unroll
                for (int q = 0; q < 16; ++q) { const float cf = gtl[e0 + q]; const unsigned* wp = (const unsigned*)&vr[q];
#pragma unroll
                    for (int i = 0; i < 4; ++i) { const auto lo = __builtin_amdgcn_cvt_pk_f32_fp8((int)wp[i], false); const auto hi = __builtin_amdgcn_cvt_pk_f32_fp8((int)wp[i], true);
                        ac[4 * i] += cf * lo[0]; ac[4 * i + 1] += cf * lo[1]; ac[4 * i + 2] += cf * hi[0]; ac[4 * i + 3] += cf * hi[1]; }
                }
            }
            float ss = 0.f;
            {
                float* hp = OUT + (size_t)tok * 1024 + lane * 16;
#pragma unroll
                for (int i = 0; i < 4; ++i) { const float4 hv = *(const float4*)(hp + 4 * i);
                    ac[4 * i] += hv.x; ac[4 * i + 1] += hv.y; ac[4 * i + 2] += hv.z; ac[4 * i + 3] += hv.w; }
#pragma unroll
                for (int i = 0; i < 16; ++i) ss += ac[i] * ac[i];
                ss = wave_sum(ss);
                const float rr = rsqrtf(ss * (1.0f / 1024.0f) + 1e-6f);
#pragma unroll
                for (int i = 0; i < 4; ++i) { const float4 gg = *(const float4*)(p.g_final + lane * 16 + 4 * i);
                    *(float4*)(hp + 4 * i) = make_float4(ac[4 * i] * rr * gg.x, ac[4 * i + 1] * rr * gg.y, ac[4 * i + 2] * rr * gg.z, ac[4 * i + 3] * rr * gg.w); }
            }
            lds_fence();
        }
    }
}

extern "C" void kernel_launch(void* const* d_in, const int* in_sizes, int n_in, void* d_out, int out_size, void* d_ws, size_t ws_size, hipStream_t stream) {
    static int grid_blocks = 0;
    if (grid_blocks == 0) {
        int dev = 0, cus = 0, per_cu = 0;
        hipGetDevice(&dev);
        hipDeviceGetAttribute(&cus, hipDeviceAttributeMultiprocessorCount, dev);
        if (hipFuncSetAttribute((const void*)fwd_mega, hipFuncAttributeMaxDynamicSharedMemorySize, LDS_BYTES) != hipSuccess) { fprintf(stderr, "hipFuncSetAttribute failed\n"); }
        if (hipOccupancyMaxActiveBlocksPerMultiprocessor(&per_cu, (const void*)fwd_mega, NTHREADS, LDS_BYTES) != hipSuccess || per_cu < 1) { fprintf(stderr, "occupancy query failed (%d)\n", per_cu); per_cu = 1; }
        (void)hipGetLastError();
        if (per_cu > 1) per_cu = 1;
        grid_blocks = cus * per_cu;
        if (ws_size < O_END) { fprintf(stderr, "workspace too small: %zu < %zu\n", ws_size, (size_t)O_END); grid_blocks = -1; }
    }
    if (grid_blocks < 0) return;
    Params p{};
    const float** pp = (const float**)&p;
    for (int i = 0; i < 30; ++i) pp[i] = (const float*)d_in[i];
    p.out = (float*)d_out; p.ws = (unsigned char*)d_ws;
    if (hipMemsetAsync((char*)d_ws + O_BAR, 0, 16384, stream) != hipSuccess) { fprintf(stderr, "memset of barrier words failed\n"); return; }
    void* args[] = {&p};
    hipError_t e = hipLaunchCooperativeKernel((const void*)fwd_mega, dim3(grid_blocks), dim3(NTHREADS), args, LDS_BYTES, stream);
    if (e != hipSuccess) fprintf(stderr, "cooperative launch failed: %s (grid %d)\n", hipGetErrorString(e), grid_blocks);
}
```

Before: 2.487 ms.

## Use pipelined 256x256 global-to-LDS GEMM for large projections and reload pointers per phase

Adds a new GEMM engine with 256x256 tiles, 64-wide K steps, direct global_load_lds staging into swizzled double-buffered LDS, an XCD-aware tile ordering and an epilogue that writes 8 values at once. The output, mix, cross-attention Q/O and PEER query projections now use it. The fused NSA/gMLP output projection is split into two passes, with the second pass reading Y back and accumulating into it. Each phase is scoped and reloads kernel pointers from an LDS table through readfirstlane, which is meant to reduce register pressure across the mega-kernel. The larger tiles aim to raise MFMA utilisation and cut redundant global traffic, but they reduce the number of tiles per CU and add an extra read/write of Y.

```diff
diff --git a/kernel.hip b/kernel.hip
--- a/kernel.hip
+++ b/kernel.hip
@@ -165,6 +165,178 @@
 }
 DEVI void store_bf16x4(bf16_t* p, float a, float b, float c, float d) { uint2 w; w.x = (unsigned)f2bf(a) | ((unsigned)f2bf(b) << 16); w.y = (unsigned)f2bf(c) | ((unsigned)f2bf(d) << 16); *(uint2*)p = w; }
 
+namespace pg8 {
+#define PG8_LAS __attribute__((address_space(3)))
+typedef unsigned short bf16_t;
+typedef short bf16x8 __attribute__((ext_vector_type(8)));
+typedef float f32x4 __attribute__((ext_vector_type(4)));
+typedef unsigned u32x4 __attribute__((ext_vector_type(4)));
+constexpr int BM = 256, BK = 64, HALF = 128, HTB = HALF * BK * 2  , STAGE_BYTES = 8 * HTB, NXCD = 8, WGM = 8;
+
+__host__ __device__ __forceinline__ int lds_byte(int r, int c) { const int st = (r >> 4) * 2 + (c >> 5), rr = r & 15, cc = c & 31, ob = rr * 64 + cc * 2; return st * 1024 + (ob ^ (((ob >> 9) & 1) << 5)); }
+__host__ __device__ __forceinline__ void stage_rc(int b, int& R, int& C) { const int st = b / 1024, sb = b % 1024, swz = sb ^ (((sb >> 9) & 1) << 5); R = (st >> 1) * 16 + swz / 64; C = (st & 1) * 32 + (swz % 64) / 2; }
+__host__ __device__ __forceinline__ int perm32(int rho) { const int n = rho >> 4, i = rho & 15; return 8 * (i >> 2) + 4 * n + (i & 3); }
+
+struct Unit { int pm, pn; };
+struct Gemm { const bf16_t* A; const bf16_t* Bt; int M, N, K; };
+
+struct StaticOrder {
+    int nM, nN, nwg, G, c;
+    __host__ __device__ void init(int M, int N, int G_, int c_) { nM = M / BM; nN = N / BM; nwg = nM * nN; G = G_; c = c_; }
+    __host__ __device__ bool next(int i, Unit& u) const {
+        const long L = (long)i * G + c; if (L >= nwg) return false;
+        int wgid = (int)L; { const int q = nwg / NXCD, r = nwg % NXCD, xcd = wgid % NXCD, off = wgid / NXCD; wgid = (xcd < r ? xcd * (q + 1) : r * (q + 1) + (xcd - r) * q) + off; }
+        const int nig = WGM * nN, gid = wgid / nig, fm = gid * WGM, gsz = (nM - fm) < WGM ? (nM - fm) : WGM;
+        u.pm = fm + ((wgid % nig) % gsz); u.pn = (wgid % nig) / gsz; return true;
+    }
+    __device__ __forceinline__ void a_ready(const Unit&) const {}
+    __device__ __forceinline__ void done(const Unit&) const {}
+};
+
+template <class Epi, class Sched, bool ALIGN_EPI = false, bool SP2 = false>
+__device__ __forceinline__ void gemm_phase(PG8_LAS unsigned char* lds, const Gemm g, const Sched& S, const Epi& E) {
+    const int tid = threadIdx.x, wid = __builtin_amdgcn_readfirstlane(tid >> 6), lane = tid & 63, wr = wid >> 2, wc = wid & 3, fr = lane & 15, fq = lane >> 4;
+    const int K = g.K, nt = K / BK;
+    unsigned voffA[2], voffB[2];
+#pragma unroll
+    for (int i = 0; i < 2; ++i) { int R, C; stage_rc(tid * 16 + i * 8192, R, C); const int Rb = Epi::PERM ? ((R & ~31) + perm32(R & 31)) : R;
+        voffA[i] = (unsigned)(R * K + C) * 2u; voffB[i] = (unsigned)(Rb * K + C) * 2u; }
+    const size_t kstep = (size_t)(BK * 2);
+    const size_t hstep = (size_t)HALF * K * 2;
+    const size_t tstep = 2 * hstep;
+    const unsigned ldsw = (unsigned)wid * 1024u;
+    const int aoff = lds_byte(wr * 64 + fr, fq * 8), boff = lds_byte(wc * 32 + fr, fq * 8);
+#define PG8_SA(b, h) (((b) * 2 + (h)) * HTB)
+#define PG8_SB(b, h) ((4 + (b) * 2 + (h)) * HTB)
+#define PG8_STAGE(bufoff, gbase, voff) do { _Pragma("unroll") for (int _i = 0; _i < 2; ++_i) \
+        __builtin_amdgcn_global_load_lds((const unsigned*)((const char*)(gbase) + (voff)[_i]), (PG8_LAS unsigned*)(lds + (bufoff) + ldsw + _i * 8192), 16, 0, 0); } while (0)
+#define PG8_LDA(dst, b, h) do { _Pragma("unroll") for (int m = 0; m < 4; ++m) _Pragma("unroll") for (int k = 0; k < 2; ++k) dst[m][k] = *(const PG8_LAS bf16x8*)(lds + PG8_SA(b, h) + aoff + m * 2048 + k * 1024); } while (0)
+#define PG8_LDB(dst, b, h) do { _Pragma("unroll") for (int n = 0; n < 2; ++n) _Pragma("unroll") for (int k = 0; k < 2; ++k) dst[n][k] = *(const PG8_LAS bf16x8*)(lds + PG8_SB(b, h) + boff + n * 2048 + k * 1024); } while (0)
+#define PG8_MMA(ai, bj, At, Bt) do { __builtin_amdgcn_s_setprio(1); _Pragma("unroll") for (int m = 0; m < 4; ++m) _Pragma("unroll") for (int n = 0; n < 2; ++n) _Pragma("unroll") for (int k = 0; k < 2; ++k) \
+        acc[ai][bj][m][n] = __builtin_amdgcn_mfma_f32_16x16x32_bf16(Bt[n][k], At[m][k], acc[ai][bj][m][n], 0, 0, 0); __builtin_amdgcn_s_setprio(0); } while (0)
+#define PG8_WAIT_V(n) asm volatile("s_waitcnt vmcnt(" #n ")" ::: "memory")
+#define PG8_WAIT_L(n) asm volatile("s_waitcnt lgkmcnt(" #n ")" ::: "memory")
+#define PG8_BAR __builtin_amdgcn_s_barrier()
+#define PG8_SCHED __builtin_amdgcn_sched_barrier(0)
+    Unit cur, nxt; int ui = 0;
+    if (!S.next(0, cur)) return;
+    f32x4 acc[2][2][4][2];
+#pragma unroll
+    for (int a = 0; a < 2; ++a)
+#pragma unroll
+        for (int b = 0; b < 2; ++b)
+#pragma unroll
+            for (int m = 0; m < 4; ++m)
+#pragma unroll
+                for (int n = 0; n < 2; ++n) acc[a][b][m][n] = (f32x4){0.f, 0.f, 0.f, 0.f};
+    bf16x8 At[4][2], B0[2][2], B1[2][2];
+    const char* cA = (const char*)g.A + (size_t)cur.pm * tstep; const char* cB = (const char*)g.Bt + (size_t)cur.pn * tstep;
+    S.a_ready(cur);
+    if constexpr (SP2) {
+        PG8_STAGE(PG8_SB(0, 0), cB, voffB); PG8_STAGE(PG8_SB(0, 1), cB + hstep, voffB); PG8_STAGE(PG8_SA(0, 0), cA, voffA); PG8_STAGE(PG8_SA(0, 1), cA + hstep, voffA);
+        if (wr == 1) PG8_BAR;
+        PG8_WAIT_V(2); PG8_BAR;
+        PG8_STAGE(PG8_SB(1, 0), cB + kstep, voffB); PG8_STAGE(PG8_SA(1, 0), cA + kstep, voffA); PG8_STAGE(PG8_SB(1, 1), cB + hstep + kstep, voffB);
+        PG8_WAIT_V(6); PG8_BAR;
+    } else {
+        PG8_STAGE(PG8_SB(0, 0), cB, voffB); PG8_STAGE(PG8_SA(0, 0), cA, voffA); PG8_STAGE(PG8_SB(0, 1), cB + hstep, voffB); PG8_STAGE(PG8_SA(0, 1), cA + hstep, voffA);
+        if (wr == 1) PG8_BAR;
+        PG8_WAIT_V(4); PG8_BAR;
+        PG8_STAGE(PG8_SB(1, 0), cB + kstep, voffB); PG8_STAGE(PG8_SA(1, 0), cA + kstep, voffA); PG8_STAGE(PG8_SB(1, 1), cB + hstep + kstep, voffB);
+        PG8_WAIT_V(6); PG8_BAR;
+    }
+    for (;;) {
+        const bool has_next = S.next(ui + 1, nxt);
+        const char* nA = has_next ? (const char*)g.A + (size_t)nxt.pm * tstep : cA; const char* nB = has_next ? (const char*)g.Bt + (size_t)nxt.pn * tstep : cB;
+        for (int t = 0; t < nt; t += 2) {
+            const bool last = (t == nt - 2);
+            const char* a1 = cA + (size_t)(t + 1) * kstep;
+            const char* a2 = last ? nA : cA + (size_t)(t + 2) * kstep; const char* b2 = last ? nB : cB + (size_t)(t + 2) * kstep;
+            const char* a3 = a2 + kstep; const char* b3 = b2 + kstep;
+            if (last && has_next) S.a_ready(nxt);
+            if constexpr (SP2) {
+            PG8_LDB(B0, 0, 0); PG8_LDB(B1, 0, 1); PG8_SCHED; PG8_LDA(At, 0, 0); PG8_STAGE(PG8_SA(1, 1), a1 + hstep, voffA);
+            PG8_WAIT_V(8); PG8_WAIT_L(0); PG8_BAR; PG8_MMA(0, 0, At, B0); PG8_MMA(0, 1, At, B1); PG8_BAR; PG8_SCHED;
+            PG8_LDA(At, 0, 1); PG8_STAGE(PG8_SB(0, 0), b2, voffB); PG8_STAGE(PG8_SB(0, 1), b2 + hstep, voffB); PG8_STAGE(PG8_SA(0, 0), a2, voffA);
+            PG8_WAIT_V(8); PG8_WAIT_L(0); PG8_BAR; PG8_MMA(1, 0, At, B0); PG8_MMA(1, 1, At, B1); PG8_BAR; PG8_SCHED;
+            PG8_LDB(B0, 1, 0); PG8_LDB(B1, 1, 1); PG8_SCHED; PG8_LDA(At, 1, 0); PG8_STAGE(PG8_SA(0, 1), a2 + hstep, voffA);
+            PG8_WAIT_V(8); PG8_WAIT_L(0); PG8_BAR; PG8_MMA(0, 0, At, B0); PG8_MMA(0, 1, At, B1); PG8_BAR; PG8_SCHED;
+            PG8_LDA(At, 1, 1); PG8_STAGE(PG8_SB(1, 0), b3, voffB); PG8_STAGE(PG8_SB(1, 1), b3 + hstep, voffB); PG8_STAGE(PG8_SA(1, 0), a3, voffA);
+            PG8_WAIT_V(8); PG8_WAIT_L(0); PG8_BAR; PG8_MMA(1, 0, At, B0); PG8_MMA(1, 1, At, B1); PG8_BAR; PG8_SCHED;
+            } else {
+            PG8_LDB(B0, 0, 0); PG8_SCHED; PG8_LDA(At, 0, 0); PG8_STAGE(PG8_SA(1, 1), a1 + hstep, voffA);
+            PG8_WAIT_L(8); PG8_BAR; PG8_WAIT_L(0); PG8_MMA(0, 0, At, B0); PG8_BAR; PG8_SCHED;
+            PG8_LDB(B1, 0, 1); PG8_STAGE(PG8_SB(0, 0), b2, voffB);
+            PG8_BAR; PG8_WAIT_L(0); PG8_MMA(0, 1, At, B1); PG8_BAR;
+            PG8_LDA(At, 0, 1); PG8_STAGE(PG8_SA(0, 0), a2, voffA);
+            PG8_BAR; PG8_WAIT_L(0); PG8_MMA(1, 0, At, B0); PG8_BAR; PG8_SCHED;
+            PG8_STAGE(PG8_SB(0, 1), b2 + hstep, voffB);
+            PG8_WAIT_V(6); PG8_BAR; PG8_MMA(1, 1, At, B1); PG8_BAR;
+            PG8_LDB(B0, 1, 0); PG8_SCHED; PG8_LDA(At, 1, 0); PG8_STAGE(PG8_SA(0, 1), a2 + hstep, voffA);
+            PG8_WAIT_L(8); PG8_BAR; PG8_WAIT_L(0); PG8_MMA(0, 0, At, B0); PG8_BAR; PG8_SCHED;
+            PG8_LDB(B1, 1, 1); PG8_STAGE(PG8_SB(1, 0), b3, voffB);
+            PG8_BAR; PG8_WAIT_L(0); PG8_MMA(0, 1, At, B1); PG8_BAR;
+            PG8_LDA(At, 1, 1); PG8_STAGE(PG8_SA(1, 0), a3, voffA);
+            PG8_BAR; PG8_WAIT_L(0); PG8_MMA(1, 0, At, B0); PG8_BAR; PG8_SCHED;
+            PG8_STAGE(PG8_SB(1, 1), b3 + hstep, voffB);
+            PG8_WAIT_V(6); PG8_BAR; PG8_MMA(1, 1, At, B1); PG8_BAR;
+            }
+        }
+        if constexpr (ALIGN_EPI) { if (wr == 0) PG8_BAR; }
+        if constexpr (!Epi::AFTER_DRAIN) { E(acc, cur, wr, wc, fr, fq); S.done(cur); }
+        if (!has_next) break;
+#pragma unroll
+        for (int a = 0; a < 2; ++a)
+#pragma unroll
+            for (int b = 0; b < 2; ++b)
+#pragma unroll
+                for (int m = 0; m < 4; ++m)
+#pragma unroll
+                    for (int n = 0; n < 2; ++n) acc[a][b][m][n] = (f32x4){0.f, 0.f, 0.f, 0.f};
+        cur = nxt; cA = nA; cB = nB; ++ui;
+        if constexpr (ALIGN_EPI) { if (wr == 1) PG8_BAR; }
+    }
+    PG8_WAIT_V(0);
+    if constexpr (!ALIGN_EPI) { if (wr == 0) PG8_BAR; }
+    PG8_BAR;
+    if constexpr (Epi::AFTER_DRAIN) { E.fused(acc, cur, wr, wc, fr, fq, lds, wid, lane); S.done(cur); }
+#undef PG8_SA
+#undef PG8_SB
+#undef PG8_STAGE
+#undef PG8_LDA
+#undef PG8_LDB
+#undef PG8_MMA
+#undef PG8_WAIT_V
+#undef PG8_WAIT_L
+#undef PG8_BAR
+#undef PG8_SCHED
+}
+}
+
+template <class F> struct EpiFn {
+    static constexpr bool PERM = true, AFTER_DRAIN = false;
+    F f;
+    DEVI void operator()(const f32x4 (&acc)[2][2][4][2], const pg8::Unit& u, int wr, int wc, int fr, int fq) const {
+#pragma unroll
+        for (int ai = 0; ai < 2; ++ai)
+#pragma unroll
+            for (int m = 0; m < 4; ++m) {
+                const int row = u.pm * 256 + ai * 128 + wr * 64 + m * 16 + fr;
+#pragma unroll
+                for (int bj = 0; bj < 2; ++bj) f(row, u.pn * 256 + bj * 128 + wc * 32 + 8 * fq, acc[ai][bj][m][0], acc[ai][bj][m][1]);
+            }
+    }
+};
+template <class F> DEVI EpiFn<F> make_epi(F f) { return EpiFn<F>{f}; }
+template <class F>
+DEVI void big_gemm(unsigned char* smem, const bf16_t* A, const bf16_t* Bt, int M, int N, int K, F f) {
+    pg8::StaticOrder S; S.init(M, N, (int)gridDim.x, (int)blockIdx.x);
+    const pg8::Gemm g{A, Bt, M, N, K};
+    const auto E = make_epi(f);
+    pg8::gemm_phase<EpiFn<F>, pg8::StaticOrder, true, true>((PG8_LAS unsigned char*)smem, g, S, E);
+}
+DEVI void store_bf16x8(bf16_t* p, const f32x4& a, const f32x4& b) { u32x4 w; w.x = cvt_pk_bf16(a[0], a[1]); w.y = cvt_pk_bf16(a[2], a[3]); w.z = cvt_pk_bf16(b[0], b[1]); w.w = cvt_pk_bf16(b[2], b[3]); *(u32x4*)p = w; }
+
 template <int DH, int R, int NCH, bool PSUM, typename KT, class RowF>
 DEVI void attend(const float* qs, float* pl, float* psum, const KT* Kb, const KT* Vb, size_t stride, RowF rowf, float (&o)[R][DH / 64], int lane) {
     float m[R], l[R];
@@ -394,32 +566,55 @@
     __syncthreads();
 }
 
-__global__ void __launch_bounds__(NTHREADS) fwd_mega(Params p) {
+DEVI void* ldptr(volatile LAS unsigned long long* tab, int i) { const unsigned long long v = tab[i];
+    const unsigned lo = __builtin_amdgcn_readfirstlane((unsigned)v), hi = __builtin_amdgcn_readfirstlane((unsigned)(v >> 32)); return (void*)(((unsigned long long)hi << 32) | lo); }
+
+__global__ void __launch_bounds__(NTHREADS) fwd_mega(Params pa) {
     extern __shared__ __attribute__((aligned(16))) unsigned char smem[];
+    const int bid = blockIdx.x, nb = gridDim.x, tid = threadIdx.x, lane = tid & 63, wave = tid >> 6;
+    volatile LAS unsigned long long* ptab = (volatile LAS unsigned long long*)(smem + LDS_BYTES - 16 - 32 * 8);
     {
         volatile LAS unsigned* st0 = (volatile LAS unsigned*)(smem + LDS_BYTES - 16);
-        if (threadIdx.x < 4) st0[threadIdx.x] = 0u;
+        if (tid < 4) st0[tid] = 0u;
+        if (tid == 0) {
+            ptab[0] = (unsigned long long)pa.x; ptab[1] = (unsigned long long)pa.mem; ptab[2] = (unsigned long long)pa.g_mix; ptab[3] = (unsigned long long)pa.w_in;
+            ptab[4] = (unsigned long long)pa.pe_k; ptab[5] = (unsigned long long)pa.w1_k; ptab[6] = (unsigned long long)pa.b1_k; ptab[7] = (unsigned long long)pa.w2_k;
+            ptab[8] = (unsigned long long)pa.pe_v; ptab[9] = (unsigned long long)pa.w1_v; ptab[10] = (unsigned long long)pa.b1_v; ptab[11] = (unsigned long long)pa.w2_v;
+            ptab[12] = (unsigned long long)pa.ln_g; ptab[13] = (unsigned long long)pa.ln_b; ptab[14] = (unsigned long long)pa.gws; ptab[15] = (unsigned long long)pa.gbs;
+            ptab[16] = (unsigned long long)pa.w_nsa_out; ptab[17] = (unsigned long long)pa.w_gmlp_out; ptab[18] = (unsigned long long)pa.w_mix_out; ptab[19] = (unsigned long long)pa.g_xattn;
+            ptab[20] = (unsigned long long)pa.g_mem; ptab[21] = (unsigned long long)pa.w_xq; ptab[22] = (unsigned long long)pa.w_xkv; ptab[23] = (unsigned long long)pa.w_xo;
+            ptab[24] = (unsigned long long)pa.g_peer; ptab[25] = (unsigned long long)pa.w_peer_q; ptab[26] = (unsigned long long)pa.sub_keys; ptab[27] = (unsigned long long)pa.peer_u;
+            ptab[28] = (unsigned long long)pa.peer_v; ptab[29] = (unsigned long long)pa.g_final; ptab[30] = (unsigned long long)pa.out; ptab[31] = (unsigned long long)pa.ws;
+        }
         __syncthreads();
     }
-    const XcdBarrier xb = xcd_barrier_post((unsigned*)(p.ws + O_BAR), (volatile LAS unsigned*)(smem + LDS_BYTES - 16));
-    const int bid = blockIdx.x, nb = gridDim.x, tid = threadIdx.x, lane = tid & 63, wave = tid >> 6;
-    unsigned char* ws = p.ws;
-    bf16_t* WIN = (bf16_t*)(ws + O_WIN); bf16_t* W1K = (bf16_t*)(ws + O_W1K); bf16_t* W1V = (bf16_t*)(ws + O_W1V);
-    bf16_t* WNSA = (bf16_t*)(ws + O_WNSA); bf16_t* WGM = (bf16_t*)(ws + O_WGM); bf16_t* WMIX = (bf16_t*)(ws + O_WMIX);
-    bf16_t* WXQ = (bf16_t*)(ws + O_WXQ); bf16_t* WXKV = (bf16_t*)(ws + O_WXKV); bf16_t* WXO = (bf16_t*)(ws + O_WXO); bf16_t* WPQ = (bf16_t*)(ws + O_WPQ);
-    float* B1F = (float*)(ws + O_B1);
-    bf16_t* HN = (bf16_t*)(ws + O_HN); bf16_t* MN = (bf16_t*)(ws + O_MN); bf16_t* KVX = (bf16_t*)(ws + O_KVX);
-    float* GATES = (float*)(ws + O_GATES); float* HID = (float*)(ws + O_HID); float* CMP = (float*)(ws + O_CMP);
-    bf16_t* Q = (bf16_t*)(ws + O_Q); bf16_t* KV6 = (bf16_t*)(ws + O_KV6); bf16_t* U = (bf16_t*)(ws + O_U); bf16_t* VG = (bf16_t*)(ws + O_VG);
-    bf16_t* MG = (bf16_t*)(ws + O_MG); bf16_t* ONSA = (bf16_t*)(ws + O_ONSA); bf16_t* OGM = (bf16_t*)(ws + O_OGM);
-    bf16_t* Y = (bf16_t*)(ws + O_Y); bf16_t* QX = (bf16_t*)(ws + O_QX); bf16_t* OX = (bf16_t*)(ws + O_OX); bf16_t* QP = (bf16_t*)(ws + O_QP);
-    float* HS = (float*)(ws + O_HS); int* HI = (int*)(ws + O_HI);
-    bf16_t* VXT = (bf16_t*)(ws + O_VXT); bf16_t* SUBK = (bf16_t*)(ws + O_SUBK);
-    bf16_t* KCB = (bf16_t*)(ws + O_CMP); bf16_t* VCT = KCB + 4 * 512 * 64;
-    unsigned char* PU8 = ws + O_U; unsigned char* PV8 = ws + O_U + 16384ull * 1024;
-    float* PSC = (float*)(ws + O_PSC);
-    float* OUT = p.out;
-
+    const XcdBarrier xb = xcd_barrier_post((unsigned*)pa.ws, (volatile LAS unsigned*)(smem + LDS_BYTES - 16));
+#define LDP(i) ((const float*)ldptr(ptab, i))
+#define PHASE_BEGIN \
+    int tid_ = threadIdx.x; asm volatile("" : "+v"(tid_)); const int tid = tid_, lane = tid & 63, wave = tid >> 6; (void)lane; (void)wave; \
+    Params p; p.x = LDP(0); p.mem = LDP(1); p.g_mix = LDP(2); p.w_in = LDP(3); p.pe_k = LDP(4); p.w1_k = LDP(5); p.b1_k = LDP(6); p.w2_k = LDP(7); p.pe_v = LDP(8); p.w1_v = LDP(9); p.b1_v = LDP(10); p.w2_v = LDP(11); \
+    p.ln_g = LDP(12); p.ln_b = LDP(13); p.gws = LDP(14); p.gbs = LDP(15); p.w_nsa_out = LDP(16); p.w_gmlp_out = LDP(17); p.w_mix_out = LDP(18); p.g_xattn = LDP(19); p.g_mem = LDP(20); p.w_xq = LDP(21); p.w_xkv = LDP(22); p.w_xo = LDP(23); \
+    p.g_peer = LDP(24); p.w_peer_q = LDP(25); p.sub_keys = LDP(26); p.peer_u = LDP(27); p.peer_v = LDP(28); p.g_final = LDP(29); p.out = (float*)ldptr(ptab, 30); p.ws = (unsigned char*)ldptr(ptab, 31); \
+    unsigned char* const ws = p.ws; \
+    bf16_t* WIN = (bf16_t*)(ws + O_WIN); bf16_t* W1K = (bf16_t*)(ws + O_W1K); bf16_t* W1V = (bf16_t*)(ws + O_W1V); \
+    bf16_t* WNSA = (bf16_t*)(ws + O_WNSA); bf16_t* WGM = (bf16_t*)(ws + O_WGM); bf16_t* WMIX = (bf16_t*)(ws + O_WMIX); \
+    bf16_t* WXQ = (bf16_t*)(ws + O_WXQ); bf16_t* WXKV = (bf16_t*)(ws + O_WXKV); bf16_t* WXO = (bf16_t*)(ws + O_WXO); bf16_t* WPQ = (bf16_t*)(ws + O_WPQ); \
+    float* B1F = (float*)(ws + O_B1); \
+    bf16_t* HN = (bf16_t*)(ws + O_HN); bf16_t* MN = (bf16_t*)(ws + O_MN); bf16_t* KVX = (bf16_t*)(ws + O_KVX); \
+    float* GATES = (float*)(ws + O_GATES); float* HID = (float*)(ws + O_HID); \
+    bf16_t* Q = (bf16_t*)(ws + O_Q); bf16_t* KV6 = (bf16_t*)(ws + O_KV6); bf16_t* U = (bf16_t*)(ws + O_U); bf16_t* VG = (bf16_t*)(ws + O_VG); \
+    bf16_t* MG = (bf16_t*)(ws + O_MG); bf16_t* ONSA = (bf16_t*)(ws + O_ONSA); bf16_t* OGM = (bf16_t*)(ws + O_OGM); \
+    bf16_t* Y = (bf16_t*)(ws + O_Y); bf16_t* QX = (bf16_t*)(ws + O_QX); bf16_t* OX = (bf16_t*)(ws + O_OX); bf16_t* QP = (bf16_t*)(ws + O_QP); \
+    float* HS = (float*)(ws + O_HS); int* HI = (int*)(ws + O_HI); \
+    bf16_t* VXT = (bf16_t*)(ws + O_VXT); bf16_t* SUBK = (bf16_t*)(ws + O_SUBK); \
+    bf16_t* KCB = (bf16_t*)(ws + O_CMP); bf16_t* VCT = KCB + 4 * 512 * 64; \
+    unsigned char* PU8 = ws + O_U; unsigned char* PV8 = ws + O_U + 16384ull * 1024; \
+    float* PSC = (float*)(ws + O_PSC); \
+    float* OUT = p.out; \
+    (void)WIN; (void)W1K; (void)W1V; (void)WNSA; (void)WGM; (void)WMIX; (void)WXQ; (void)WXKV; (void)WXO; (void)WPQ; (void)B1F; (void)HN; (void)MN; (void)KVX; (void)GATES; (void)HID; (void)Q; (void)KV6; (void)U; (void)VG; \
+    (void)MG; (void)ONSA; (void)OGM; (void)Y; (void)QX; (void)OX; (void)QP; (void)HS; (void)HI; (void)VXT; (void)SUBK; (void)KCB; (void)VCT; (void)PU8; (void)PV8; (void)PSC; (void)OUT;
+
+    { PHASE_BEGIN
     {
         float* tile = (float*)smem;
         for (int j = bid; j < 3424; j += nb) {
@@ -440,6 +635,7 @@
             else rmsnorm_row_bf16(p.mem + (size_t)(r - 16384) * 1024, p.g_mem, MN + (size_t)(r - 16384) * 1024, lane);
         }
         for (int i = bid * NTHREADS + tid; i < 16 * 128 * 128; i += nb * NTHREADS) SUBK[(i & ~16383) + pk_koff((i >> 7) & 127, i & 127)] = f2bf(p.sub_keys[i]);
+        for (int i = bid * NTHREADS + tid; i < 2 * 2048 * 256 / 4; i += nb * NTHREADS) ((float4*)HID)[i] = make_float4(0.f, 0.f, 0.f, 0.f);
         if (bid == nb - 1) {
             const int kv = tid >> 8, n = tid & 255;
             const float* pe = kv ? p.pe_v : p.pe_k; const float* w1 = kv ? p.w1_v : p.w1_k; const float* b1 = kv ? p.b1_v : p.b1_k;
@@ -448,35 +644,36 @@
             B1F[kv * 256 + n] = a;
         }
     }
-    xcd_barrier(xb);
-
-    {
-        auto epi = [&](int r, int c, const f32x4& v) {
-            if (c < 512) { const float qs_ = 0.125f * 1.4426950408889634f; store_bf16x4(Q + (size_t)r * 512 + c, v[0] * qs_, v[1] * qs_, v[2] * qs_, v[3] * qs_); }
+    }
+    xcd_barrier(xb);
+
+    { PHASE_BEGIN
+    {
+        auto epi = [&](int r, int c, const f32x4& v0, const f32x4& v1) {
+            if (c < 512) { const float qs_ = 0.125f * 1.4426950408889634f; store_bf16x8(Q + (size_t)r * 512 + c, v0 * qs_, v1 * qs_); }
             else if (c < 1280) { const int w = (c - 512) >> 7, cc = (c - 512) & 127;
-                if (w == 3 || w == 5) { const int b_ = r >> 13, t_ = r & 8191, g_ = cc >> 6, d_ = cc & 63;
+                const int b_ = r >> 13, t_ = r & 8191, g_ = cc >> 6, d_ = cc & 63;
+                if (w == 3 || w == 5) {
                     bf16_t* vt = KV6 + (size_t)w * 16384 * 128 + (size_t)(b_ * 2 + g_) * 8192 * 64 + nsa_voff(t_, d_);
-                    vt[0] = f2bf(v[0]); vt[8] = f2bf(v[1]); vt[16] = f2bf(v[2]); vt[24] = f2bf(v[3]); }
-                else if (w == 2 || w == 4) { const int b_ = r >> 13, t_ = r & 8191, g_ = cc >> 6, d_ = cc & 63;
-                    store_bf16x4(KV6 + (size_t)w * 16384 * 128 + (size_t)(b_ * 2 + g_) * 8192 * 64 + nsa_koff(t_, d_), v[0], v[1], v[2], v[3]); }
-                else store_bf16x4(KV6 + ((size_t)w * 16384 + r) * 128 + cc, v[0], v[1], v[2], v[3]); }
-            else if (c < 1792) store_bf16x4(U + (size_t)r * 512 + (c - 1280), gelu_f(v[0]), gelu_f(v[1]), gelu_f(v[2]), gelu_f(v[3]));
-            else if (c < 2304) store_bf16x4(VG + (size_t)r * 512 + (c - 1792), gelu_f(v[0]), gelu_f(v[1]), gelu_f(v[2]), gelu_f(v[3]));
-            else if (c < 4352) store_bf16x4(MG + (size_t)r * 2048 + (c - 2304), sigmoid_f(v[0]), sigmoid_f(v[1]), sigmoid_f(v[2]), sigmoid_f(v[3]));
-            else if (c < 4376) { float* gp = GATES + (size_t)r * 24 + (c - 4352); gp[0] = sigmoid_f(v[0]); gp[1] = sigmoid_f(v[1]); gp[2] = sigmoid_f(v[2]); gp[3] = sigmoid_f(v[3]); }
+                    vt[0] = f2bf(v0[0]); vt[8] = f2bf(v0[1]); vt[16] = f2bf(v0[2]); vt[24] = f2bf(v0[3]); vt[32] = f2bf(v1[0]); vt[40] = f2bf(v1[1]); vt[48] = f2bf(v1[2]); vt[56] = f2bf(v1[3]); }
+                else if (w == 2 || w == 4) store_bf16x8(KV6 + (size_t)w * 16384 * 128 + (size_t)(b_ * 2 + g_) * 8192 * 64 + nsa_koff(t_, d_), v0, v1);
+                else store_bf16x8(KV6 + ((size_t)w * 16384 + r) * 128 + cc, v0, v1); }
+            else if (c < 2304) { bf16_t* dst = c < 1792 ? U + (size_t)r * 512 + (c - 1280) : VG + (size_t)r * 512 + (c - 1792);
+                f32x4 a, b;
+#pragma unroll
+                for (int e = 0; e < 4; ++e) { a[e] = gelu_f(v0[e]); b[e] = gelu_f(v1[e]); }
+                store_bf16x8(dst, a, b); }
+            else { f32x4 a, b;
+#pragma unroll
+                for (int e = 0; e < 4; ++e) { a[e] = sigmoid_f(v0[e]); b[e] = sigmoid_f(v1[e]); }
+                store_bf16x8(MG + (size_t)r * 2048 + (c - 2304), a, b); }
         };
-        gemm_run(RowMajorA{HN, 1024}, WIN, 1024, 128, 35, epi, smem, bid, nb);
-        auto epi2 = [&](int r, int c, const f32x4& v) {
-            const int b_ = r >> 8, m_ = r & 255;
-            if (c < 1024) { const int h_ = c >> 8, d_ = c & 255; store_bf16x4(KVX + (size_t)(b_ * 4 + h_) * 65536 + xat_koff(m_, d_), v[0], v[1], v[2], v[3]); }
-            else { const int hd = c - 1024, h_ = hd >> 8, d_ = hd & 255;
-                bf16_t* vt = VXT + (size_t)(b_ * 4 + h_) * 65536 + xat_voff(m_, d_);
-                vt[0] = f2bf(v[0]); vt[8] = f2bf(v[1]); vt[16] = f2bf(v[2]); vt[24] = f2bf(v[3]); } };
-        gemm_run(RowMajorA{MN, 1024}, WXKV, 1024, 4, 16, epi2, smem, bid, nb);
-        for (int i = bid * NTHREADS + tid; i < 2 * 2048 * 256 / 4; i += nb * NTHREADS) ((float4*)HID)[i] = make_float4(0.f, 0.f, 0.f, 0.f);
-    }
-    xcd_barrier(xb);
-
+        big_gemm(smem, HN, WIN, 16384, 4352, 1024, epi);
+    }
+    }
+    xcd_barrier(xb);
+
+    { PHASE_BEGIN
     {
         for (int task = bid; task < 256; task += nb) {
             if (task < 128) {
@@ -560,9 +757,21 @@
             }
         }
     }
-    xcd_barrier(xb);
-
-    {
+    }
+    xcd_barrier(xb);
+
+    { PHASE_BEGIN
+    {
+        auto epig = [&](int r, int c, const f32x4& v) { if (c < 24) { float* gp = GATES + (size_t)r * 24 + c; gp[0] = sigmoid_f(v[0]); gp[1] = sigmoid_f(v[1]); gp[2] = sigmoid_f(v[2]); gp[3] = sigmoid_f(v[3]); } };
+        gemm_run(RowMajorA{HN, 1024}, WIN + (size_t)4352 * 1024, 1024, 128, 1, epig, smem, bid, nb);
+        auto epi2 = [&](int r, int c, const f32x4& v) {
+            const int b_ = r >> 8, m_ = r & 255;
+            if (c < 1024) { const int h_ = c >> 8, d_ = c & 255; store_bf16x4(KVX + (size_t)(b_ * 4 + h_) * 65536 + xat_koff(m_, d_), v[0], v[1], v[2], v[3]); }
+            else { const int hd = c - 1024, h_ = hd >> 8, d_ = hd & 255;
+                bf16_t* vt = VXT + (size_t)(b_ * 4 + h_) * 65536 + xat_voff(m_, d_);
+                vt[0] = f2bf(v[0]); vt[8] = f2bf(v[1]); vt[16] = f2bf(v[2]); vt[24] = f2bf(v[3]); } };
+        gemm_run(RowMajorA{MN, 1024}, WXKV, 1024, 4, 16, epi2, smem, bid, nb);
+        __syncthreads();
         float* gl = (float*)smem + wave * 256;
         for (int task = bid * 8 + wave; task < 2 * 2044; task += nb * 8) {
             const int kv = task >= 2044 ? 1 : 0, r = task - kv * 2044;
@@ -580,8 +789,10 @@
         }
         if (bid == 0 && tid < 256) { const int bg = tid >> 6, n = tid & 63; KCB[(size_t)bg * 512 * 64 + nsa_koff(511, n)] = 0; VCT[(size_t)bg * 512 * 64 + nsa_voff(511, n)] = 0; }
     }
-    xcd_barrier(xb);
-
+    }
+    xcd_barrier(xb);
+
+    { PHASE_BEGIN
     {
         float* impL = (float*)smem + wave * 1024;
         int* sidxL = (int*)(impL + 512);
@@ -711,52 +922,45 @@
         if (pass == 0) xcd_barrier(xb);
       }
     }
-    xcd_barrier(xb);
-
-    {
-        bf16_t* As = (bf16_t*)smem; bf16_t* Bs = As + 128 * G_LD;
-        const int wm = wave >> 2, wn = wave & 3;
-        for (int tl = bid; tl < 128 * 8; tl += nb) {
-            const int mt = tl >> 3, nt = tl & 7;
-            f32x4 a1[4][2], a2[4][2];
-#pragma unroll
-            for (int i = 0; i < 4; ++i)
-#pragma unroll
-                for (int j = 0; j < 2; ++j) { a1[i][j] = (f32x4){0.f, 0.f, 0.f, 0.f}; a2[i][j] = (f32x4){0.f, 0.f, 0.f, 0.f}; }
-            gemm_tile(a1, RowMajorA{ONSA, 512}, mt * 128, WNSA + (size_t)nt * 128 * 512, 512, 512, As, Bs);
-            gemm_tile(a2, RowMajorA{OGM, 512}, mt * 128, WGM + (size_t)nt * 128 * 512, 512, 512, As, Bs);
-#pragma unroll
-            for (int i = 0; i < 4; ++i)
-#pragma unroll
-                for (int j = 0; j < 2; ++j) {
-                    const int r = mt * 128 + wm * 64 + i * 16 + (lane & 15), c = nt * 128 + wn * 32 + j * 16 + (lane >> 4) * 4;
-                    float m0[8], m1[8];
-                    const uint2 w0 = *(const uint2*)(MG + (size_t)r * 2048 + c), w1 = *(const uint2*)(MG + (size_t)r * 2048 + 1024 + c);
-                    m0[0] = __uint_as_float(w0.x << 16); m0[1] = __uint_as_float(w0.x & 0xffff0000u); m0[2] = __uint_as_float(w0.y << 16); m0[3] = __uint_as_float(w0.y & 0xffff0000u);
-                    m1[0] = __uint_as_float(w1.x << 16); m1[1] = __uint_as_float(w1.x & 0xffff0000u); m1[2] = __uint_as_float(w1.y << 16); m1[3] = __uint_as_float(w1.y & 0xffff0000u);
-                    store_bf16x4(Y + (size_t)r * 1024 + c, m0[0] * a1[i][j][0] + m1[0] * a2[i][j][0], m0[1] * a1[i][j][1] + m1[1] * a2[i][j][1],
-                                 m0[2] * a1[i][j][2] + m1[2] * a2[i][j][2], m0[3] * a1[i][j][3] + m1[3] * a2[i][j][3]);
-                }
-        }
-    }
-    xcd_barrier(xb);
-
-    {
-        auto epi = [&](int r, int c, const f32x4& v) { const float4 xv = *(const float4*)(p.x + (size_t)r * 1024 + c);
-            *(float4*)(OUT + (size_t)r * 1024 + c) = make_float4(xv.x + v[0], xv.y + v[1], xv.z + v[2], xv.w + v[3]); };
-        gemm_run(RowMajorA{Y, 1024}, WMIX, 1024, 128, 8, epi, smem, bid, nb);
-    }
-    xcd_barrier(xb);
-
+    }
+    xcd_barrier(xb);
+
+    { PHASE_BEGIN
+    {
+        auto unpack8 = [](const u32x4& w, f32x4& a, f32x4& b) { a[0] = __uint_as_float(w.x << 16); a[1] = __uint_as_float(w.x & 0xffff0000u); a[2] = __uint_as_float(w.y << 16); a[3] = __uint_as_float(w.y & 0xffff0000u);
+            b[0] = __uint_as_float(w.z << 16); b[1] = __uint_as_float(w.z & 0xffff0000u); b[2] = __uint_as_float(w.w << 16); b[3] = __uint_as_float(w.w & 0xffff0000u); };
+        auto e1 = [&](int r, int c, const f32x4& v0, const f32x4& v1) { f32x4 m0, m1; unpack8(*(const u32x4*)(MG + (size_t)r * 2048 + c), m0, m1); store_bf16x8(Y + (size_t)r * 1024 + c, m0 * v0, m1 * v1); };
+        big_gemm(smem, ONSA, WNSA, 16384, 1024, 512, e1);
+        auto e2 = [&](int r, int c, const f32x4& v0, const f32x4& v1) { f32x4 m0, m1, y0, y1; unpack8(*(const u32x4*)(MG + (size_t)r * 2048 + 1024 + c), m0, m1); unpack8(*(const u32x4*)(Y + (size_t)r * 1024 + c), y0, y1);
+            store_bf16x8(Y + (size_t)r * 1024 + c, y0 + m0 * v0, y1 + m1 * v1); };
+        big_gemm(smem, OGM, WGM, 16384, 1024, 512, e2);
+    }
+    }
+    xcd_barrier(xb);
+
+    { PHASE_BEGIN
+    {
+        auto epi = [&](int r, int c, const f32x4& v0, const f32x4& v1) { const float* xp = p.x + (size_t)r * 1024 + c; float* op = OUT + (size_t)r * 1024 + c;
+            *(f32x4*)op = *(const f32x4*)xp + v0; *(f32x4*)(op + 4) = *(const f32x4*)(xp + 4) + v1; };
+        big_gemm(smem, Y, WMIX, 16384, 1024, 1024, epi);
+    }
+    }
+    xcd_barrier(xb);
+
+    { PHASE_BEGIN
     for (int r = bid * 8 + wave; r < 16384; r += nb * 8) rmsnorm_row_bf16(OUT + (size_t)r * 1024, p.g_xattn, HN + (size_t)r * 1024, lane);
-    xcd_barrier(xb);
-
-    {
-        auto epi = [&](int r, int c, const f32x4& v) { store_bf16x4(QX + (size_t)r * 1024 + c, v[0] * 0.0625f, v[1] * 0.0625f, v[2] * 0.0625f, v[3] * 0.0625f); };
-        gemm_run(RowMajorA{HN, 1024}, WXQ, 1024, 128, 8, epi, smem, bid, nb);
-    }
-    xcd_barrier(xb);
-
+    }
+    xcd_barrier(xb);
+
+    { PHASE_BEGIN
+    {
+        auto epi = [&](int r, int c, const f32x4& v0, const f32x4& v1) { store_bf16x8(QX + (size_t)r * 1024 + c, v0 * 0.0625f, v1 * 0.0625f); };
+        big_gemm(smem, HN, WXQ, 16384, 1024, 1024, epi);
+    }
+    }
+    xcd_barrier(xb);
+
+    { PHASE_BEGIN
     {
         const int c = lane & 15, hg = lane >> 4, rk = 8 * (c >> 2) + (c & 3);
         for (int task = bid * 8 + wave; task < 4096; task += nb * 8) {
@@ -803,15 +1007,18 @@
             for (int dt = 0; dt < 16; ++dt) store_bf16x4(op + dt * 16, o[dt][0] * inv, o[dt][1] * inv, o[dt][2] * inv, o[dt][3] * inv);
         }
     }
-    xcd_barrier(xb);
-
-    {
-        auto epi = [&](int r, int c, const f32x4& v) { float4* hp = (float4*)(OUT + (size_t)r * 1024 + c); const float4 hv = *hp;
-            *hp = make_float4(hv.x + v[0], hv.y + v[1], hv.z + v[2], hv.w + v[3]); };
-        gemm_run(RowMajorA{OX, 1024}, WXO, 1024, 128, 8, epi, smem, bid, nb);
-    }
-    xcd_barrier(xb);
-
+    }
+    xcd_barrier(xb);
+
+    { PHASE_BEGIN
+    {
+        auto epi = [&](int r, int c, const f32x4& v0, const f32x4& v1) { float* op = OUT + (size_t)r * 1024 + c; *(f32x4*)op = *(const f32x4*)op + v0; *(f32x4*)(op + 4) = *(const f32x4*)(op + 4) + v1; };
+        big_gemm(smem, OX, WXO, 16384, 1024, 1024, epi);
+    }
+    }
+    xcd_barrier(xb);
+
+    { PHASE_BEGIN
     for (int r = bid * 8 + wave; r < 16384; r += nb * 8) rmsnorm_row_bf16(OUT + (size_t)r * 1024, p.g_peer, HN + (size_t)r * 1024, lane);
     {
         for (int row = bid * 8 + wave; row < 32768; row += nb * 8) {
@@ -834,14 +1041,18 @@
             if (lane == 0) PSC[row] = ldexpf(1.0f, ex - 8);
         }
     }
-    xcd_barrier(xb);
-
-    {
-        auto epi = [&](int r, int c, const f32x4& v) { store_bf16x4(QP + (size_t)r * 2048 + c, v[0], v[1], v[2], v[3]); };
-        gemm_run(RowMajorA{HN, 1024}, WPQ, 1024, 128, 16, epi, smem, bid, nb);
-    }
-    xcd_barrier(xb);
-
+    }
+    xcd_barrier(xb);
+
+    { PHASE_BEGIN
+    {
+        auto epi = [&](int r, int c, const f32x4& v0, const f32x4& v1) { store_bf16x8(QP + (size_t)r * 2048 + c, v0, v1); };
+        big_gemm(smem, HN, WPQ, 16384, 2048, 1024, epi);
+    }
+    }
+    xcd_barrier(xb);
+
+    { PHASE_BEGIN
     {
         const int c = lane & 15, hg = lane >> 4;
         for (int task = bid * 8 + wave; task < 16384; task += nb * 8) {
@@ -875,8 +1086,10 @@
             }
         }
     }
-    xcd_barrier(xb);
-
+    }
+    xcd_barrier(xb);
+
+    { PHASE_BEGIN
     {
         int* exl = (int*)smem + wave * 256; float* gtl = (float*)(exl + 128);
         for (int tok = bid * 8 + wave; tok < 16384; tok += nb * 8) {
@@ -973,6 +1186,7 @@
             lds_fence();
         }
     }
+    }
 }
 
 extern "C" void kernel_launch(void* const* d_in, const int* in_sizes, int n_in, void* d_out, int out_size, void* d_ws, size_t ws_size, hipStream_t stream) {
```

Result: faster. 2.060 ms (-17.2%).
